# Performance work log

Measured on AMD Instinct MI355X. Metric: run time of the kernel, lower is better.

Reference implementation:

```python
"""One inference step (DEPTH layers) of a hybrid recurrent decoder trunk, run for a prompt group and a sample group that share the same parameters.

Per layer (pre-RMSNorm, plain residual adds):
  x += 0.5 * SwiGLU_1(RMSNorm(x))                          # first macaron half-step FFN
  h  = RMSNorm(x)
  [q | f | i | g | xr | yr | gA | gB] = h @ w_in           # ONE combined input projection
  branch A: HGRN2 gated linear recurrence (8 heads, state 128x128 per head), chunkwise causal form,
            per-head RMSNorm and silu output gate
  branch B: Griffin RG-LRU: width-4 causal depthwise conv -> RG-LRU (associative scan) * gelu(yr)
  m  = sigmoid(gA) * (oA @ w_a_up) + sigmoid(gB) * (oB @ w_b_up)   # per-channel sigmoid-gated merge
  x += m @ w_out                                           # ONE output projection
  x += 0.5 * SwiGLU_2(RMSNorm(x))                          # second macaron half-step FFN
Final RMSNorm.

Inputs:
  x_prompt   (BATCH, SEQ, D_MODEL)          new sequences, positions 0..SEQ-1
  x_sample   (DEC_BATCH, DEC_SEQ, D_MODEL)  new tokens at positions PAST_LEN..PAST_LEN+DEC_SEQ-1
  state_hgrn (DEPTH, DEC_BATCH, HGRN_HEADS, HGRN_DK, HGRN_DV)  HGRN2 matrix states after PAST_LEN tokens
  state_lru  (DEPTH, DEC_BATCH, LRU_WIDTH)                      RG-LRU hidden states
  state_conv (DEPTH, DEC_BATCH, CONV_W-1, LRU_WIDTH)            last 3 conv-input rows
  + weights (leading DEPTH axis per layer).
Output tuple:
  y_prompt        (BATCH, SEQ, D_MODEL)
  y_sample        (DEC_BATCH, DEC_SEQ, D_MODEL)
  new_hgrn_prompt (DEPTH, BATCH, HGRN_HEADS, HGRN_DK, HGRN_DV)
  new_lru_prompt  (DEPTH, BATCH, LRU_WIDTH)
  new_conv_prompt (DEPTH, BATCH, CONV_W-1, LRU_WIDTH)
  new_hgrn_sample (DEPTH, DEC_BATCH, HGRN_HEADS, HGRN_DK, HGRN_DV)
  new_lru_sample  (DEPTH, DEC_BATCH, LRU_WIDTH)
  new_conv_sample (DEPTH, DEC_BATCH, CONV_W-1, LRU_WIDTH)
"""
import jax, jax.numpy as jnp
from jax import lax
import numpy as np

D_MODEL = 1024
BATCH = 8
SEQ = 2048
DEPTH = 1
DEC_BATCH = 128
DEC_SEQ = 1

HGRN_HEADS = 8
HGRN_DK = 128
HGRN_F = HGRN_HEADS * HGRN_DK
HGRN_DV = D_MODEL // HGRN_HEADS
HGRN_V = HGRN_HEADS * HGRN_DV
HGRN_CHUNK = 64
LRU_WIDTH = D_MODEL
LRU_BLOCKS = 8
LRU_BW = LRU_WIDTH // LRU_BLOCKS
LRU_C = 8.0
CONV_W = 4
D_FF = 2816
EPS = 1e-6
IN_SPLITS = (HGRN_F, HGRN_F, HGRN_V, HGRN_V, LRU_WIDTH, LRU_WIDTH, D_MODEL, D_MODEL)
IN_WIDTH = HGRN_F * 2 + HGRN_V * 2 + LRU_WIDTH * 2 + D_MODEL * 2


def rmsnorm(x, g):
    xf = x.astype(jnp.float32)
    y = xf * lax.rsqrt(jnp.mean(xf * xf, axis=-1, keepdims=True) + EPS)
    return (y * g.astype(jnp.float32)).astype(x.dtype)


def swiglu(x, w_gate, w_up, w_down):
    return (jax.nn.silu(x @ w_gate) * (x @ w_up)) @ w_down


def hgrn2_chunked(q, logf, k, v, s0):
    """Per-token causal HGRN2 recurrence S_t = diag(f_t) S_{t-1} + k_t v_t^T, o_t = S_t^T q_t,
    evaluated in chunks. q, logf, k: (B,T,H,DK); v: (B,T,H,DV); s0: (B,H,DK,DV) float32.
    Padding rows use log f = 0 and k = 0, leaving the state unchanged."""
    B, T, H, DK = q.shape
    DV = v.shape[-1]
    C = min(HGRN_CHUNK, T)
    pad = (-T) % C
    nc = (T + pad) // C

    def prep(a):
        a = jnp.pad(a, ((0, 0), (0, pad), (0, 0), (0, 0)))
        return a.reshape(B, nc, C, H, a.shape[-1]).transpose(1, 0, 3, 2, 4)

    qc, gc, kc, vc = prep(q), prep(logf), prep(k), prep(v)
    mask = jnp.tril(jnp.ones((C, C), dtype=bool))

    def step(S, inp):
        qi, gi, ki, vi = inp
        b = jnp.cumsum(gi, axis=2)
        bl = b[:, :, -1:, :]
        qe = qi * jnp.exp(b)
        ke = ki * jnp.exp(-b)
        inter = jnp.einsum('bhck,bhkv->bhcv', qe, S)
        A = jnp.where(mask, jnp.einsum('bhck,bhsk->bhcs', qe, ke), 0.0)
        intra = jnp.einsum('bhcs,bhsv->bhcv', A, vi)
        S_new = jnp.exp(bl[:, :, 0, :])[..., None] * S + jnp.einsum(
            'bhsk,bhsv->bhkv', ki * jnp.exp(bl - b), vi)
        return S_new, inter + intra

    s_fin, o = lax.scan(step, s0, (qc, gc, kc, vc))
    o = o.transpose(1, 0, 3, 2, 4).reshape(B, nc * C, H, DV)[:, :T]
    return o, s_fin


def causal_conv(x, buf, w, b):
    """Depthwise causal conv of width CONV_W. x: (B,T,D), buf: (B,CONV_W-1,D) previous inputs."""
    T = x.shape[1]
    xc = jnp.concatenate([buf.astype(x.dtype), x], axis=1)
    out = b
    for j in range(CONV_W):
        out = out + xc[:, j:j + T] * w[j]
    return out, xc[:, -(CONV_W - 1):]


def block_diag(x, w, b):
    B, T, D = x.shape
    xb = x.reshape(B, T, LRU_BLOCKS, LRU_BW)
    return jnp.einsum('btnc,ncd->btnd', xb, w).reshape(B, T, D) + b


def rglru(x, r, i, lam, h0):
    """RG-LRU: h_t = a_t h_{t-1} + sqrt(1 - a_t^2) (i_t x_t), a_t = sigmoid(lam)^(c r_t). float32."""
    log_a = -LRU_C * r * jax.nn.softplus(-lam)
    a = jnp.exp(log_a)
    mult = jnp.sqrt(-jnp.expm1(2.0 * log_a))
    bterm = mult * (i * x)
    bterm = bterm.at[:, 0].add(a[:, 0] * h0)

    def combine(l, rr):
        a1, b1 = l
        a2, b2 = rr
        return a1 * a2, a2 * b1 + b2

    _, h = lax.associative_scan(combine, (a, bterm), axis=1)
    return h, h[:, -1]


def layer(x, s_hgrn, h_lru, c_conv, lb,
          n1, f1g, f1u, f1d, nmix, w_in, o_norm, conv_w, conv_b,
          w_a, b_a, w_x, b_x, lam, w_a_up, w_b_up, w_out, n3, f2g, f2u, f2d):
    f32 = jnp.float32
    B, T, _ = x.shape
    x = x + 0.5 * swiglu(rmsnorm(x, n1), f1g, f1u, f1d)
    h = rmsnorm(x, nmix)
    proj = h @ w_in
    idx = [int(v) for v in np.cumsum(IN_SPLITS)[:-1]]
    q, fpre, vin, gout, xr, yr, ga, gb = jnp.split(proj, idx, axis=-1)

    lbf = lb.astype(f32)
    f = lbf + (1.0 - lbf) * jax.nn.sigmoid(fpre.astype(f32))
    logf = jnp.log(f)
    kk = 1.0 - f
    qh = jax.nn.silu(q.astype(f32)).reshape(B, T, HGRN_HEADS, HGRN_DK)
    oA, s_new = hgrn2_chunked(qh, logf.reshape(B, T, HGRN_HEADS, HGRN_DK),
                              kk.reshape(B, T, HGRN_HEADS, HGRN_DK),
                              vin.astype(f32).reshape(B, T, HGRN_HEADS, HGRN_DV),
                              s_hgrn.astype(f32))
    oA = oA * lax.rsqrt(jnp.mean(oA * oA, axis=-1, keepdims=True) + EPS)
    oA = oA.reshape(B, T, HGRN_V) * o_norm.astype(f32) * jax.nn.silu(gout.astype(f32))
    oA = oA.astype(x.dtype)

    xc, c_new = causal_conv(xr, c_conv, conv_w, conv_b)
    r = jax.nn.sigmoid(block_diag(xc, w_a, b_a).astype(f32))
    ig = jax.nn.sigmoid(block_diag(xc, w_x, b_x).astype(f32))
    hs, h_new = rglru(xc.astype(f32), r, ig, lam.astype(f32), h_lru.astype(f32))
    oB = (hs.astype(x.dtype) * jax.nn.gelu(yr))

    m = jax.nn.sigmoid(ga) * (oA @ w_a_up) + jax.nn.sigmoid(gb) * (oB @ w_b_up)
    x = x + m @ w_out
    x = x + 0.5 * swiglu(rmsnorm(x, n3), f2g, f2u, f2d)
    return x, s_new, h_new, c_new


def setup_inputs(seed: int = 0) -> dict:
    key = jax.random.key(seed)
    ks = jax.random.split(key, 32)
    f32 = jnp.float32
    nrm = lambda k, shape, s: (jax.random.normal(k, shape, f32) * s)
    gain = lambda k, shape: 1.0 + 0.05 * jax.random.normal(k, shape, f32)
    u = jax.random.uniform(ks[20], (DEPTH, LRU_WIDTH), f32, 0.9, 0.999)
    sl = u ** (1.0 / LRU_C)
    lam = jnp.log(sl) - jnp.log1p(-sl)
    return {
        "x_prompt": nrm(ks[0], (BATCH, SEQ, D_MODEL), 1.0),
        "x_sample": nrm(ks[1], (DEC_BATCH, DEC_SEQ, D_MODEL), 1.0),
        "state_hgrn": nrm(ks[2], (DEPTH, DEC_BATCH, HGRN_HEADS, HGRN_DK, HGRN_DV), 0.5),
        "state_lru": nrm(ks[3], (DEPTH, DEC_BATCH, LRU_WIDTH), 0.5),
        "state_conv": nrm(ks[4], (DEPTH, DEC_BATCH, CONV_W - 1, LRU_WIDTH), 1.0),
        "ffn1_norm": gain(ks[5], (DEPTH, D_MODEL)),
        "ffn1_w_gate": nrm(ks[6], (DEPTH, D_MODEL, D_FF), D_MODEL ** -0.5),
        "ffn1_w_up": nrm(ks[7], (DEPTH, D_MODEL, D_FF), D_MODEL ** -0.5),
        "ffn1_w_down": nrm(ks[8], (DEPTH, D_FF, D_MODEL), D_FF ** -0.5),
        "mix_norm": gain(ks[9], (DEPTH, D_MODEL)),
        "w_in": nrm(ks[10], (DEPTH, D_MODEL, IN_WIDTH), D_MODEL ** -0.5),
        "hgrn_lower_bounds": nrm(ks[11], (DEPTH + 1, HGRN_F), 0.1),
        "hgrn_out_norm": gain(ks[12], (DEPTH, HGRN_V)),
        "conv_w": nrm(ks[13], (DEPTH, CONV_W, LRU_WIDTH), CONV_W ** -0.5),
        "conv_b": nrm(ks[14], (DEPTH, LRU_WIDTH), 0.01),
        "lru_w_a": nrm(ks[15], (DEPTH, LRU_BLOCKS, LRU_BW, LRU_BW), LRU_BW ** -0.5),
        "lru_b_a": nrm(ks[16], (DEPTH, LRU_WIDTH), 0.01),
        "lru_w_x": nrm(ks[17], (DEPTH, LRU_BLOCKS, LRU_BW, LRU_BW), LRU_BW ** -0.5),
        "lru_b_x": nrm(ks[18], (DEPTH, LRU_WIDTH), 0.01),
        "lru_lambda": lam,
        "w_a_up": nrm(ks[21], (DEPTH, HGRN_V, D_MODEL), HGRN_V ** -0.5),
        "w_b_up": nrm(ks[22], (DEPTH, LRU_WIDTH, D_MODEL), LRU_WIDTH ** -0.5),
        "w_out": nrm(ks[23], (DEPTH, D_MODEL, D_MODEL), D_MODEL ** -0.5),
        "ffn2_norm": gain(ks[24], (DEPTH, D_MODEL)),
        "ffn2_w_gate": nrm(ks[25], (DEPTH, D_MODEL, D_FF), D_MODEL ** -0.5),
        "ffn2_w_up": nrm(ks[26], (DEPTH, D_MODEL, D_FF), D_MODEL ** -0.5),
        "ffn2_w_down": nrm(ks[27], (DEPTH, D_FF, D_MODEL), D_FF ** -0.5),
        "final_norm": gain(ks[28], (D_MODEL,)),
    }


def reference(x_prompt, x_sample, state_hgrn, state_lru, state_conv,
              ffn1_norm, ffn1_w_gate, ffn1_w_up, ffn1_w_down, mix_norm, w_in,
              hgrn_lower_bounds, hgrn_out_norm, conv_w, conv_b,
              lru_w_a, lru_b_a, lru_w_x, lru_b_x, lru_lambda,
              w_a_up, w_b_up, w_out, ffn2_norm, ffn2_w_gate, ffn2_w_up, ffn2_w_down,
              final_norm):
    lb_all = jnp.cumsum(jax.nn.softmax(hgrn_lower_bounds.astype(jnp.float32), axis=0), axis=0)

    def run(x, s_in, h_in, c_in):
        s_out, h_out, c_out = [], [], []
        for l in range(DEPTH):
            x, s, h, c = layer(
                x, s_in[l], h_in[l], c_in[l], lb_all[l],
                ffn1_norm[l], ffn1_w_gate[l], ffn1_w_up[l], ffn1_w_down[l], mix_norm[l], w_in[l],
                hgrn_out_norm[l], conv_w[l], conv_b[l], lru_w_a[l], lru_b_a[l], lru_w_x[l], lru_b_x[l],
                lru_lambda[l], w_a_up[l], w_b_up[l], w_out[l],
                ffn2_norm[l], ffn2_w_gate[l], ffn2_w_up[l], ffn2_w_down[l])
            s_out.append(s)
            h_out.append(h)
            c_out.append(c)
        return rmsnorm(x, final_norm), jnp.stack(s_out), jnp.stack(h_out), jnp.stack(c_out)

    bp = x_prompt.shape[0]
    s0 = jnp.zeros((DEPTH, bp, HGRN_HEADS, HGRN_DK, HGRN_DV), jnp.float32)
    h0 = jnp.zeros((DEPTH, bp, LRU_WIDTH), jnp.float32)
    c0 = jnp.zeros((DEPTH, bp, CONV_W - 1, LRU_WIDTH), x_prompt.dtype)
    y_prompt, hgrn_p, lru_p, conv_p = run(x_prompt, s0, h0, c0)
    y_sample, hgrn_s, lru_s, conv_s = run(x_sample, state_hgrn, state_lru, state_conv)
    return (y_prompt, y_sample, hgrn_p, lru_p, conv_p, hgrn_s, lru_s, conv_s)
```

## Files before the change

### kernel.hip

```cpp
#include <hip/hip_runtime.h>
#include <hip/hip_cooperative_groups.h>
#include <cstdio>
namespace cg = cooperative_groups;

#define LAS __attribute__((address_space(3)))
typedef unsigned short u16;
typedef short bf16x8 __attribute__((ext_vector_type(8)));
typedef float f32x4 __attribute__((ext_vector_type(4)));
typedef unsigned u32x4 __attribute__((ext_vector_type(4)));
typedef unsigned u32x2 __attribute__((ext_vector_type(2)));

constexpr int TP = 16384, TS = 128, NTOK = TP + TS, DM = 1024, DFF = 2816, SEQ = 2048;
constexpr float EPSV = 1e-6f;
constexpr int LDS_BYTES = 147456;

constexpr size_t SLOT = (size_t)TP * DM * 2;
constexpr size_t SSLOT = (size_t)256 * DM * 2;
constexpr size_t WS_WGU = 0;
constexpr size_t WS_WD = WS_WGU + (size_t)5632 * 1024 * 2;
constexpr size_t WS_WIN = WS_WD + (size_t)1024 * 2816 * 2;
constexpr size_t WS_WBD = WS_WIN + (size_t)8192 * 1024 * 2;
constexpr size_t WS_WAUP = WS_WBD + (size_t)8 * 256 * 256 * 2;
constexpr size_t WS_WBUP = WS_WAUP + (size_t)1024 * 1024 * 2;
constexpr size_t WS_WOUT = WS_WBUP + (size_t)1024 * 1024 * 2;
constexpr size_t WS_X1 = WS_WOUT + (size_t)1024 * 1024 * 2;
constexpr size_t WS_HN = WS_X1 + (size_t)16640 * DM * 4;
constexpr size_t WS_R0 = WS_HN + SLOT;
constexpr size_t WS_R1 = WS_R0 + SLOT;
constexpr size_t WS_R2 = WS_R1 + SLOT;
constexpr size_t WS_SIDE = WS_R2 + SLOT;
constexpr size_t WS_ACTS = WS_SIDE + 11 * SSLOT;
constexpr size_t WS_BL = WS_ACTS + (size_t)256 * DFF * 2;
constexpr size_t WS_AGG = WS_BL + (size_t)2048 * 128 * 4;
constexpr size_t WS_LB = WS_AGG + (size_t)256 * 1024 * 8;
constexpr size_t WS_LC = WS_LB + 4096;
constexpr size_t WS_BAR = WS_LC + 4096;
constexpr size_t WS_END = WS_BAR + 16384;
static_assert(WS_END <= (size_t)268435456, "workspace too large");
constexpr size_t O_YP = 0, O_YS = 16777216, O_HP = 16908288, O_LP = 17956864, O_CP = 17965056, O_HS = 17989632, O_LS = 34766848, O_CS = 34897920;

struct Params { const float* in[28]; float* out; unsigned char* ws; };
struct B16 { u16* p; u16* s; };

typedef __bf16 bf16x2_t __attribute__((ext_vector_type(2)));
typedef float f32x2_t __attribute__((ext_vector_type(2)));
__device__ __forceinline__ unsigned pk(float lo, float hi) { const f32x2_t v = {lo, hi}; const bf16x2_t b = __builtin_convertvector(v, bf16x2_t); return __builtin_bit_cast(unsigned, b); }
__device__ __forceinline__ float blo(unsigned w) { return __uint_as_float(w << 16); }
__device__ __forceinline__ float bhi(unsigned w) { return __uint_as_float(w & 0xffff0000u); }
__device__ __forceinline__ float b2f(u16 b) { return __uint_as_float(((unsigned)b) << 16); }
__device__ __forceinline__ u16 f2b(float f) { return (u16)(pk(f, 0.f) & 0xffffu); }
__device__ __forceinline__ float sigm(float x) { return __builtin_amdgcn_rcpf(1.f + __builtin_amdgcn_exp2f(-1.4426950408889634f * x)); }
__device__ __forceinline__ float silu(float x) { return x * __builtin_amdgcn_rcpf(1.f + __builtin_amdgcn_exp2f(-1.4426950408889634f * x)); }
__device__ __forceinline__ float gelu_t(float x) { const float x2 = x * x; const float t = x2 * (-0.10294324f) + (-2.3022082f); return x * __builtin_amdgcn_rcpf(1.f + __builtin_amdgcn_exp2f(x * t)); }
__device__ __forceinline__ unsigned pkh(float lo, float hi) { const _Float16 a = (_Float16)lo, b = (_Float16)hi; return (unsigned)__builtin_bit_cast(u16, a) | ((unsigned)__builtin_bit_cast(u16, b) << 16); }
__device__ __forceinline__ float h2f(u16 h) { return (float)__builtin_bit_cast(_Float16, h); }
__device__ __forceinline__ u32x4 pack8(const float* o) { u32x4 r; r.x = pk(o[0], o[1]); r.y = pk(o[2], o[3]); r.z = pk(o[4], o[5]); r.w = pk(o[6], o[7]); return r; }
__device__ __forceinline__ void unpack8(u32x4 w, float* o) { o[0] = blo(w.x); o[1] = bhi(w.x); o[2] = blo(w.y); o[3] = bhi(w.y); o[4] = blo(w.z); o[5] = bhi(w.z); o[6] = blo(w.w); o[7] = bhi(w.w); }
template <class T> __device__ __forceinline__ T* asg(T* p) { return (T*)(__attribute__((address_space(1))) T*)p; }
__device__ __forceinline__ unsigned char* opq(unsigned char* p) { return p; }
__device__ __forceinline__ int opqv(int v) { asm volatile("" : "+v"(v)); return v; }
#define TIDX opqv((int)threadIdx.x)
struct F8 { f32x4 a, b; };
__device__ __forceinline__ F8 unpack8v(u32x4 w) { F8 r; r.a = (f32x4){blo(w.x), bhi(w.x), blo(w.y), bhi(w.y)}; r.b = (f32x4){blo(w.z), bhi(w.z), blo(w.w), bhi(w.w)}; return r; }
__device__ __forceinline__ u32x4 pack8v(f32x4 a, f32x4 b) { u32x4 r; r.x = pk(a.x, a.y); r.y = pk(a.z, a.w); r.z = pk(b.x, b.y); r.w = pk(b.z, b.w); return r; }
__device__ __forceinline__ u32x4 pack8h(f32x4 a, f32x4 b) { u32x4 r; r.x = pkh(a.x, a.y); r.y = pkh(a.z, a.w); r.z = pkh(b.x, b.y); r.w = pkh(b.z, b.w); return r; }
__device__ __forceinline__ f32x4 sig4(f32x4 v) { return (f32x4){sigm(v.x), sigm(v.y), sigm(v.z), sigm(v.w)}; }
__device__ __forceinline__ f32x4 silu4(f32x4 v) { return (f32x4){silu(v.x), silu(v.y), silu(v.z), silu(v.w)}; }
__device__ __forceinline__ f32x4 gelu4(f32x4 v) { return (f32x4){gelu_t(v.x), gelu_t(v.y), gelu_t(v.z), gelu_t(v.w)}; }
__device__ __forceinline__ f32x4 log4(f32x4 v) { return (f32x4){__logf(v.x), __logf(v.y), __logf(v.z), __logf(v.w)}; }
__device__ __forceinline__ u32x2 pk4(f32x4 v) { u32x2 o; o.x = pk(v.x, v.y); o.y = pk(v.z, v.w); return o; }
__device__ __forceinline__ f32x4 up4(u32x2 w) { return (f32x4){blo(w.x), bhi(w.x), blo(w.y), bhi(w.y)}; }
__device__ __forceinline__ float wave_sum(float v) {
#pragma unroll
    for (int o = 32; o >= 1; o >>= 1) v += __shfl_xor(v, o, 64);
    return v;
}

constexpr int BM = 256, BK = 64, HALF = 128, HTB = HALF * BK * 2;
__device__ __forceinline__ int lds_byte(int r, int c) { const int st = (r >> 4) * 2 + (c >> 5), rr = r & 15, cc = c & 31, ob = rr * 64 + cc * 2; return st * 1024 + (ob ^ (((ob >> 9) & 1) << 5)); }
__device__ __forceinline__ void stage_rc(int b, int& R, int& C) { const int st = b / 1024, sb = b % 1024, swz = sb ^ (((sb >> 9) & 1) << 5); R = (st >> 1) * 16 + swz / 64; C = (st & 1) * 32 + (swz % 64) / 2; }
__device__ __forceinline__ int perm32(int rho) { const int n = rho >> 4, i = rho & 15; return 8 * (i >> 2) + 4 * n + (i & 3); }

struct Unit { int pm, pn, sub; const char* a; const char* b; };

__device__ __forceinline__ bool tile_of(long L, int nM, int nN, int& pm, int& pn) {
    const int nwg = nM * nN; if (L >= nwg) return false;
    int wgid = (int)L; { const int q = nwg / 8, r = nwg % 8, xcd = wgid % 8, off = wgid / 8; wgid = (xcd < r ? xcd * (q + 1) : r * (q + 1) + (xcd - r) * q) + off; }
    const int nig = 8 * nN, gid = wgid / nig, fm = gid * 8, gsz = (nM - fm) < 8 ? (nM - fm) : 8;
    pm = fm + ((wgid % nig) % gsz); pn = (wgid % nig) / gsz; return true;
}

template <class Epi, class Sched>
__device__ __forceinline__ void gemm_phase(LAS unsigned char* lds, const int K, const int lda, const Sched& S, const Epi& E) {
    const int tid = TIDX, wid = __builtin_amdgcn_readfirstlane(tid >> 6), lane = tid & 63, wr = wid >> 2, wc = wid & 3, fr = lane & 15, fq = lane >> 4;
    const int nt = K / BK;
    unsigned voffA[2], voffB[2];
#pragma unroll
    for (int i = 0; i < 2; ++i) { int R, C; stage_rc(tid * 16 + i * 8192, R, C); const int Rb = Epi::PERM ? ((R & ~31) + perm32(R & 31)) : R;
        voffA[i] = (unsigned)(R * lda + C) * 2u; voffB[i] = (unsigned)(Rb * K + C) * 2u; }
    const size_t kstep = (size_t)(BK * 2);
    const size_t hstepA = (size_t)HALF * lda * 2, hstepB = (size_t)HALF * K * 2;
    const unsigned ldsw = (unsigned)wid * 1024u;
    const int aoff = lds_byte(wr * 64 + fr, fq * 8), boff = lds_byte(wc * 32 + fr, fq * 8);
#define G_SA(b, h) (((b) * 2 + (h)) * HTB)
#define G_SB(b, h) ((4 + (b) * 2 + (h)) * HTB)
#define G_STAGE(bufoff, gbase, voff) do { _Pragma("unroll") for (int _i = 0; _i < 2; ++_i) \
        __builtin_amdgcn_global_load_lds((const unsigned*)((const char*)(gbase) + (voff)[_i]), (LAS unsigned*)(lds + (bufoff) + ldsw + _i * 8192), 16, 0, 0); } while (0)
#define G_LDA(dst, b, h) do { _Pragma("unroll") for (int m = 0; m < 4; ++m) _Pragma("unroll") for (int k = 0; k < 2; ++k) dst[m][k] = *(const LAS bf16x8*)(lds + G_SA(b, h) + aoff + m * 2048 + k * 1024); } while (0)
#define G_LDB(dst, b, h) do { _Pragma("unroll") for (int n = 0; n < 2; ++n) _Pragma("unroll") for (int k = 0; k < 2; ++k) dst[n][k] = *(const LAS bf16x8*)(lds + G_SB(b, h) + boff + n * 2048 + k * 1024); } while (0)
#define G_MMA(ai, bj, At, Bt) do { __builtin_amdgcn_s_setprio(1); _Pragma("unroll") for (int m = 0; m < 4; ++m) _Pragma("unroll") for (int n = 0; n < 2; ++n) _Pragma("unroll") for (int k = 0; k < 2; ++k) \
        acc[ai][bj][m][n] = __builtin_amdgcn_mfma_f32_16x16x32_bf16(Bt[n][k], At[m][k], acc[ai][bj][m][n], 0, 0, 0); __builtin_amdgcn_s_setprio(0); } while (0)
#define G_WAIT_V(n) asm volatile("s_waitcnt vmcnt(" #n ")" ::: "memory")
#define G_WAIT_L(n) asm volatile("s_waitcnt lgkmcnt(" #n ")" ::: "memory")
#define G_BAR __builtin_amdgcn_s_barrier()
#define G_SCHED __builtin_amdgcn_sched_barrier(0)
    Unit cur, nxt; int ui = 0;
    if (!S.next(0, cur)) return;
    f32x4 acc[2][2][4][2];
#pragma unroll
    for (int a = 0; a < 2; ++a)
#pragma unroll
        for (int b = 0; b < 2; ++b)
#pragma unroll
            for (int m = 0; m < 4; ++m)
#pragma unroll
                for (int n = 0; n < 2; ++n) acc[a][b][m][n] = (f32x4){0.f, 0.f, 0.f, 0.f};
    bf16x8 At[4][2], B0[2][2], B1[2][2];
    const char* cA = cur.a; const char* cB = cur.b;
    G_STAGE(G_SB(0, 0), cB, voffB); G_STAGE(G_SA(0, 0), cA, voffA); G_STAGE(G_SB(0, 1), cB + hstepB, voffB); G_STAGE(G_SA(0, 1), cA + hstepA, voffA);
    if (wr == 1) G_BAR;
    G_WAIT_V(4); G_BAR;
    G_STAGE(G_SB(1, 0), cB + kstep, voffB); G_STAGE(G_SA(1, 0), cA + kstep, voffA); G_STAGE(G_SB(1, 1), cB + hstepB + kstep, voffB);
    G_WAIT_V(6); G_BAR;
    for (;;) {
        const bool has_next = S.next(ui + 1, nxt);
        const char* nA = has_next ? nxt.a : cA; const char* nB = has_next ? nxt.b : cB;
        for (int t = 0; t < nt; t += 2) {
            const bool last = (t == nt - 2);
            const char* a1 = cA + (size_t)(t + 1) * kstep;
            const char* a2 = last ? nA : cA + (size_t)(t + 2) * kstep; const char* b2 = last ? nB : cB + (size_t)(t + 2) * kstep;
            const char* a3 = a2 + kstep; const char* b3 = b2 + kstep;
            G_LDB(B0, 0, 0); G_SCHED; G_LDA(At, 0, 0); G_STAGE(G_SA(1, 1), a1 + hstepA, voffA);
            G_WAIT_L(8); G_BAR; G_WAIT_L(0); G_MMA(0, 0, At, B0); G_BAR; G_SCHED;
            G_LDB(B1, 0, 1); G_STAGE(G_SB(0, 0), b2, voffB);
            G_BAR; G_WAIT_L(0); G_MMA(0, 1, At, B1); G_BAR;
            G_LDA(At, 0, 1); G_STAGE(G_SA(0, 0), a2, voffA);
            G_BAR; G_WAIT_L(0); G_MMA(1, 0, At, B0); G_BAR; G_SCHED;
            G_STAGE(G_SB(0, 1), b2 + hstepB, voffB);
            G_WAIT_V(6); G_BAR; G_MMA(1, 1, At, B1); G_BAR;
            G_LDB(B0, 1, 0); G_SCHED; G_LDA(At, 1, 0); G_STAGE(G_SA(0, 1), a2 + hstepA, voffA);
            G_WAIT_L(8); G_BAR; G_WAIT_L(0); G_MMA(0, 0, At, B0); G_BAR; G_SCHED;
            G_LDB(B1, 1, 1); G_STAGE(G_SB(1, 0), b3, voffB);
            G_BAR; G_WAIT_L(0); G_MMA(0, 1, At, B1); G_BAR;
            G_LDA(At, 1, 1); G_STAGE(G_SA(1, 0), a3, voffA);
            G_BAR; G_WAIT_L(0); G_MMA(1, 0, At, B0); G_BAR; G_SCHED;
            G_STAGE(G_SB(1, 1), b3 + hstepB, voffB);
            G_WAIT_V(6); G_BAR; G_MMA(1, 1, At, B1); G_BAR;
        }
        E(acc, cur, wr, wc, fr, fq);
        if (!has_next) break;
#pragma unroll
        for (int a = 0; a < 2; ++a)
#pragma unroll
            for (int b = 0; b < 2; ++b)
#pragma unroll
                for (int m = 0; m < 4; ++m)
#pragma unroll
                    for (int n = 0; n < 2; ++n) acc[a][b][m][n] = (f32x4){0.f, 0.f, 0.f, 0.f};
        cur = nxt; cA = nA; cB = nB; ++ui;
    }
    G_WAIT_V(0);
    if (wr == 0) G_BAR;
    G_BAR;
#undef G_SA
#undef G_SB
#undef G_STAGE
#undef G_LDA
#undef G_LDB
#undef G_MMA
#undef G_WAIT_V
#undef G_WAIT_L
#undef G_BAR
#undef G_SCHED
}

struct SchedLim {
    const u16* Ap; const u16* As; const u16* Bt; int lda, K, nN, G, c; int lim;
    __device__ __forceinline__ bool next(int i, Unit& u) const {
        int pm, pn; if (i >= lim || !tile_of((long)(i & 1) * G + c, 64, nN, pm, pn)) return false;
        u.pm = pm; u.pn = pn; u.sub = 0;
        u.a = (const char*)(Ap + (size_t)pm * 256 * lda);
        u.b = (const char*)(Bt + (size_t)pn * 256 * K); return true;
    }
};
struct SchedSimple {
    const u16* Ap; const u16* As; const u16* Bt; int lda, K, nN, G, c; int acol_per_pn;
    __device__ __forceinline__ bool next(int i, Unit& u) const {
        int pm, pn; if (!tile_of((long)i * G + c, 64, nN, pm, pn)) return false;
        u.pm = pm; u.pn = pn; u.sub = 0;
        u.a = (const char*)((pm < 64 ? Ap + (size_t)pm * 256 * lda : As) + (size_t)(pn >> 1) * acol_per_pn);
        u.b = (const char*)(Bt + (size_t)pn * 256 * K); return true;
    }
};
struct SchedMerge {
    B16 hn, oa, ob; const u16* Win; const u16* Waup; const u16* Wbup; int G, c;
    __device__ __forceinline__ bool next(int i, Unit& u) const {
        int pm, pn; if (!tile_of((long)(i >> 2) * G + c, 64, 4, pm, pn)) return false;
        const int sub = i & 3; u.pm = pm; u.pn = pn; u.sub = sub;
        const unsigned long long m1 = (sub == 1) ? ~0ull : 0ull, m3 = (sub == 3) ? ~0ull : 0ull, m0 = ~(m1 | m3);
        const u16* abp = (const u16*)(((unsigned long long)oa.p & m1) | ((unsigned long long)ob.p & m3) | ((unsigned long long)hn.p & m0));
        const u16* abs_ = (const u16*)(((unsigned long long)oa.s & m1) | ((unsigned long long)ob.s & m3) | ((unsigned long long)hn.s & m0));
        const u16* bb = (const u16*)(((unsigned long long)Waup & m1) | ((unsigned long long)Wbup & m3) | ((unsigned long long)(Win + (size_t)(sub == 0 ? 6144 : 7168) * DM) & m0));
        u.a = (const char*)(pm < 64 ? abp + (size_t)pm * 256 * DM : abs_);
        u.b = (const char*)(bb + (size_t)pn * 256 * DM); return true;
    }
};

struct EpiGU {
    static constexpr bool PERM = true; B16 act;
    __device__ __forceinline__ void operator()(const f32x4 (&acc)[2][2][4][2], const Unit& u, int wr, int wc, int fr, int fq) const {
        u16* base = (u.pm < 64 ? act.p + (size_t)u.pm * 256 * DFF : act.s) + u.pn * 128 + wc * 32 + 8 * fq;
#pragma unroll
        for (int ai = 0; ai < 2; ++ai)
#pragma unroll
            for (int m = 0; m < 4; ++m) {
                const int rt = ai * 128 + wr * 64 + m * 16 + fr; float o[8];
#pragma unroll
                for (int n = 0; n < 2; ++n)
#pragma unroll
                    for (int j = 0; j < 4; ++j) o[n * 4 + j] = silu(acc[ai][0][m][n][j]) * acc[ai][1][m][n][j];
                *(u32x4*)(base + (size_t)rt * DFF) = pack8(o);
            }
    }
};
template <bool R16> struct EpiResT {
    static constexpr bool PERM = true; const void* rp; u16* out; float scale;
    __device__ __forceinline__ void operator()(const f32x4 (&acc)[2][2][4][2], const Unit& u, int wr, int wc, int fr, int fq) const {
        const size_t o0 = (size_t)(u.pm * 256 + wr * 64 + fr) * DM + u.pn * 256 + wc * 32 + 8 * fq;
#pragma unroll
        for (int ai = 0; ai < 2; ++ai)
#pragma unroll
            for (int m = 0; m < 4; ++m) {
#pragma unroll
                for (int bj = 0; bj < 2; ++bj) { const size_t off = o0 + (size_t)(ai * 128 + m * 16) * DM + bj * 128;
                    f32x4 r0, r1;
                    if (R16) { const F8 rv = unpack8v(*(const u32x4*)((const u16*)rp + off)); r0 = rv.a; r1 = rv.b; }
                    else { r0 = *(const f32x4*)((const float*)rp + off); r1 = *(const f32x4*)((const float*)rp + off + 4); }
                    *(u32x4*)(out + off) = pack8v(r0 + scale * acc[ai][bj][m][0], r1 + scale * acc[ai][bj][m][1]); }
                asm volatile("" ::: "memory");
            }
    }
};
template <int MODE> __device__ __forceinline__ void ina_store(u16* base, const f32x4 (&acc)[2][2][4][2], const float* lbp) {
#pragma unroll
    for (int bj = 0; bj < 2; ++bj) {
        f32x4 l0 = (f32x4){0.f, 0.f, 0.f, 0.f}, l1 = l0;
        (void)lbp; (void)l0; (void)l1;
#pragma unroll
        for (int ai = 0; ai < 2; ++ai)
#pragma unroll
            for (int m = 0; m < 4; ++m) {
                u16* d = base + (size_t)(ai * 128 + m * 16) * DM + bj * 128;
                if (MODE == 1) *(u32x4*)d = pack8h(acc[ai][bj][m][0], acc[ai][bj][m][1]);
                else *(u32x4*)d = pack8v(acc[ai][bj][m][0], acc[ai][bj][m][1]);
            }
    }
}
struct EpiInA {
    static constexpr bool PERM = true; B16 qs, lf, v, gs; const float* lbv;
    __device__ __forceinline__ void operator()(const f32x4 (&acc)[2][2][4][2], const Unit& u, int wr, int wc, int fr, int fq) const {
        const int seg = u.pn >> 2, cs = (u.pn & 3) * 256 + wc * 32 + 8 * fq;
        const size_t ro = cs + (size_t)(wr * 64 + fr) * DM; const size_t po = (size_t)u.pm * 256 * DM; const bool pr = u.pm < 64;
        if (seg == 0) { u16* qp = qs.p; u16* qsm = qs.s; ina_store<0>((pr ? qp + po : qsm) + ro, acc, lbv); }
        else if (seg == 1) { u16* qp = lf.p; u16* qsm = lf.s; ina_store<1>((pr ? qp + po : qsm) + ro, acc, lbv + cs); }
        else if (seg == 2) { u16* qp = v.p; u16* qsm = v.s; ina_store<2>((pr ? qp + po : qsm) + ro, acc, lbv); }
        else { u16* qp = gs.p; u16* qsm = gs.s; ina_store<0>((pr ? qp + po : qsm) + ro, acc, lbv); }
    }
};
struct EpiNull { static constexpr bool PERM = true; float* sink;
    __device__ __forceinline__ void operator()(const f32x4 (&acc)[2][2][4][2], const Unit& u, int wr, int wc, int fr, int fq) const {
        float t = 0.f;
#pragma unroll
        for (int ai = 0; ai < 2; ++ai)
#pragma unroll
            for (int bj = 0; bj < 2; ++bj)
#pragma unroll
                for (int m = 0; m < 4; ++m)
#pragma unroll
                    for (int n = 0; n < 2; ++n) t += acc[ai][bj][m][n].x + acc[ai][bj][m][n].y + acc[ai][bj][m][n].z + acc[ai][bj][m][n].w;
        if (t == 12345.678f) sink[0] = t;
    }
};
struct EpiInBP {
    static constexpr bool PERM = true; u16* dst; int ldp;
    __device__ __forceinline__ void operator()(const f32x4 (&acc)[2][2][4][2], const Unit& u, int wr, int wc, int fr, int fq) const {
        const int seg = u.pn >> 2, cs = (u.pn & 3) * 256 + wc * 32 + 8 * fq;
        u16* base = dst + (size_t)u.pm * 256 * ldp + cs + (size_t)(wr * 64 + fr) * ldp;
        if (seg == 0) {
#pragma unroll
            for (int ai = 0; ai < 2; ++ai)
#pragma unroll
                for (int m = 0; m < 4; ++m)
#pragma unroll
                    for (int bj = 0; bj < 2; ++bj) *(u32x4*)(base + (size_t)(ai * 128 + m * 16) * ldp + bj * 128) = pack8v(acc[ai][bj][m][0], acc[ai][bj][m][1]);
        } else {
#pragma unroll
            for (int ai = 0; ai < 2; ++ai)
#pragma unroll
                for (int m = 0; m < 4; ++m)
#pragma unroll
                    for (int bj = 0; bj < 2; ++bj) *(u32x4*)(base + (size_t)(ai * 128 + m * 16) * ldp + bj * 128) = pack8v(gelu4(acc[ai][bj][m][0]), gelu4(acc[ai][bj][m][1]));
        }
    }
};
struct EpiInB {
    static constexpr bool PERM = true; B16 xr, yg;
    __device__ __forceinline__ void operator()(const f32x4 (&acc)[2][2][4][2], const Unit& u, int wr, int wc, int fr, int fq) const {
        const int seg = u.pn >> 2, cs = (u.pn & 3) * 256 + wc * 32 + 8 * fq;
        u16* base = (u.pm < 64 ? (seg == 0 ? +xr.p : +yg.p) + (size_t)u.pm * 256 * DM : (seg == 0 ? +xr.s : +yg.s)) + cs + (size_t)(wr * 64 + fr) * DM;
        if (seg == 0) {
#pragma unroll
            for (int ai = 0; ai < 2; ++ai)
#pragma unroll
                for (int m = 0; m < 4; ++m)
#pragma unroll
                    for (int bj = 0; bj < 2; ++bj) *(u32x4*)(base + (size_t)(ai * 128 + m * 16) * DM + bj * 128) = pack8v(acc[ai][bj][m][0], acc[ai][bj][m][1]);
        } else {
#pragma unroll
            for (int ai = 0; ai < 2; ++ai)
#pragma unroll
                for (int m = 0; m < 4; ++m)
#pragma unroll
                    for (int bj = 0; bj < 2; ++bj) *(u32x4*)(base + (size_t)(ai * 128 + m * 16) * DM + bj * 128) = pack8v(acc[ai][bj][m][0], acc[ai][bj][m][1]);
        }
    }
};
__device__ __forceinline__ f32x4 nexpm1_4(f32x4 x) { const f32x4 p = 1.f + x * (0.5f + x * (0.16666667f + x * (0.041666668f + x * (0.008333334f + x * 0.0013888889f)))); return -x * p; }
__device__ __forceinline__ f32x4 sqrt4(f32x4 v) { return (f32x4){sqrtf(fmaxf(v.x, 0.f)), sqrtf(fmaxf(v.y, 0.f)), sqrtf(fmaxf(v.z, 0.f)), sqrtf(fmaxf(v.w, 0.f))}; }
struct EpiBD {
    static constexpr bool PERM = true; B16 xc, bt; const float* ba; const float* bx; const float* lc;
    __device__ __forceinline__ void operator()(const f32x4 (&acc)[2][2][4][2], const Unit& u, int wr, int wc, int fr, int fq) const {
        const int ch = u.pn * 128 + wc * 32 + 8 * fq;
        u16* xb = (u.pm < 64 ? xc.p + (size_t)u.pm * 256 * DM : xc.s) + ch + (size_t)(wr * 64 + fr) * DM; u16* bb = (u.pm < 64 ? bt.p + (size_t)u.pm * 256 * DM : bt.s) + ch + (size_t)(wr * 64 + fr) * DM;
#pragma unroll
        for (int n = 0; n < 2; ++n) {
            const f32x4 cba = *(const f32x4*)(ba + ch + 4 * n), cbx = *(const f32x4*)(bx + ch + 4 * n), cl = *(const f32x4*)(lc + ch + 4 * n);
#pragma unroll
            for (int ai = 0; ai < 2; ++ai)
#pragma unroll
                for (int m = 0; m < 4; ++m) {
                    const size_t off = (size_t)(ai * 128 + m * 16) * DM + 4 * n;
                    const u32x2 xw = *(const u32x2*)(xb + off); const f32x4 xv = (f32x4){blo(xw.x), bhi(xw.x), blo(xw.y), bhi(xw.y)};
                    const f32x4 r = sig4(acc[ai][0][m][n] + cba), ig = sig4(acc[ai][1][m][n] + cbx);
                    const f32x4 la = r * cl; const f32x4 bo = sqrt4(nexpm1_4(2.f * la)) * ig * xv;
                    u32x2 o1, o2; o1.x = pk(la.x, la.y); o1.y = pk(la.z, la.w); o2.x = pk(bo.x, bo.y); o2.y = pk(bo.z, bo.w);
                    *(u32x2*)(xb + off) = o1; *(u32x2*)(bb + off) = o2;
                    if (m & 1) asm volatile("" ::: "memory");
                }
        }
    }
};
struct EpiMerge {
    static constexpr bool PERM = true; B16 gt, ta, mb;
    __device__ __forceinline__ void operator()(const f32x4 (&acc)[2][2][4][2], const Unit& u, int wr, int wc, int fr, int fq) const {
        const size_t ro = ((u.pm < 64) ? (size_t)u.pm * 256 * DM : 0) + u.pn * 256 + wc * 32 + 8 * fq + (size_t)(wr * 64 + fr) * DM;
        u16* g = (u.pm < 64 ? +gt.p : +gt.s) + ro; u16* t = (u.pm < 64 ? +ta.p : +ta.s) + ro; u16* mo = (u.pm < 64 ? +mb.p : +mb.s) + ro;
        const int sub = u.sub;
        if (sub == 0 || sub == 2) {
#pragma unroll
            for (int ai = 0; ai < 2; ++ai)
#pragma unroll
                for (int m = 0; m < 4; ++m)
#pragma unroll
                    for (int bj = 0; bj < 2; ++bj) *(u32x4*)(g + (size_t)(ai * 128 + m * 16) * DM + bj * 128) = pack8v(sig4(acc[ai][bj][m][0]), sig4(acc[ai][bj][m][1]));
        } else if (sub == 1) {
#pragma unroll
            for (int ai = 0; ai < 2; ++ai)
#pragma unroll
                for (int m = 0; m < 4; ++m)
#pragma unroll
                    for (int bj = 0; bj < 2; ++bj) { const size_t off = (size_t)(ai * 128 + m * 16) * DM + bj * 128; const F8 gv = unpack8v(*(const u32x4*)(g + off));
                        *(u32x4*)(t + off) = pack8v(gv.a * acc[ai][bj][m][0], gv.b * acc[ai][bj][m][1]); if (bj) asm volatile("" ::: "memory"); }
        } else {
#pragma unroll
            for (int ai = 0; ai < 2; ++ai)
#pragma unroll
                for (int m = 0; m < 4; ++m)
#pragma unroll
                    for (int bj = 0; bj < 2; ++bj) { const size_t off = (size_t)(ai * 128 + m * 16) * DM + bj * 128; const F8 gv = unpack8v(*(const u32x4*)(g + off)), tv = unpack8v(*(const u32x4*)(t + off));
                        *(u32x4*)(mo + off) = pack8v(tv.a + gv.a * acc[ai][bj][m][0], tv.b + gv.b * acc[ai][bj][m][1]); if (bj) asm volatile("" ::: "memory"); }
        }
    }
};

__device__ __forceinline__ void tconv_tile(const float* src, int N, int K, int kt, int nt, u16* dst, int mode, float* tile) {
    const int tid = TIDX;
    const int c4 = (tid & 15) * 4;
#pragma unroll
    for (int p = 0; p < 2; ++p) { const int r = (tid >> 4) + 32 * p; const f32x4 v = *(const f32x4*)(src + (size_t)(kt * 64 + r) * N + nt * 64 + c4);
        tile[r * 65 + c4] = v.x; tile[r * 65 + c4 + 1] = v.y; tile[r * 65 + c4 + 2] = v.z; tile[r * 65 + c4 + 3] = v.w; }
    __syncthreads();
    const int n = tid >> 3, k8 = (tid & 7) * 8; float f[8];
#pragma unroll
    for (int j = 0; j < 8; ++j) f[j] = tile[(k8 + j) * 65 + n];
    const int ng = nt * 64 + n; const int drow = mode == 0 ? ng : ((ng >> 7) * 256 + (mode == 2 ? 128 : 0) + (ng & 127));
    *(u32x4*)(dst + (size_t)drow * K + kt * 64 + k8) = pack8(f);
    __syncthreads();
}
__device__ __forceinline__ void conv_matrix(const float* src, int K, int N, u16* dst, int mode, int t, float* tile) {
    const int ntn = N / 64; tconv_tile(src, N, K, t / ntn, t % ntn, dst, mode, tile);
}
template <bool S16>
__device__ __forceinline__ void norm_rows(const void* sp, const void* ss, const float* gain, B16 dst) {
    const int lane = TIDX & 63, gw = blockIdx.x * 8 + (TIDX >> 6), nw = gridDim.x * 8;
    f32x4 g[4];
#pragma unroll
    for (int i = 0; i < 4; ++i) g[i] = *(const f32x4*)(gain + i * 256 + lane * 4);
    for (int row = gw; row < NTOK; row += nw) {
        f32x4 v[4]; float s = 0.f;
        if (S16) { const u16* src = row < TP ? (const u16*)sp + (size_t)row * DM : (const u16*)ss + (size_t)(row - TP) * DM;
#pragma unroll
            for (int i = 0; i < 4; ++i) v[i] = up4(*(const u32x2*)(src + i * 256 + lane * 4)); }
        else { const float* src = row < TP ? (const float*)sp + (size_t)row * DM : (const float*)ss + (size_t)(row - TP) * DM;
#pragma unroll
            for (int i = 0; i < 4; ++i) v[i] = *(const f32x4*)(src + i * 256 + lane * 4); }
#pragma unroll
        for (int i = 0; i < 4; ++i) s += v[i].x * v[i].x + v[i].y * v[i].y + v[i].z * v[i].z + v[i].w * v[i].w;
        s = wave_sum(s); const float rs = rsqrtf(s * (1.f / DM) + EPSV);
        u16* d = (row < TP ? dst.p + (size_t)row * DM : dst.s + (size_t)(row - TP) * DM);
#pragma unroll
        for (int i = 0; i < 4; ++i) { u32x2 w; w.x = pk(v[i].x * rs * g[i].x, v[i].y * rs * g[i].y); w.y = pk(v[i].z * rs * g[i].z, v[i].w * rs * g[i].w); *(u32x2*)(d + i * 256 + lane * 4) = w; }
    }
}
__device__ __forceinline__ void final_norm(const u16* x, const float* gain, float* yp, float* ys) {
    const int lane = TIDX & 63, gw = blockIdx.x * 8 + (TIDX >> 6), nw = gridDim.x * 8;
    f32x4 g[4];
#pragma unroll
    for (int i = 0; i < 4; ++i) g[i] = *(const f32x4*)(gain + i * 256 + lane * 4);
    for (int row = gw; row < NTOK; row += nw) {
        const u16* src = x + (size_t)row * DM;
        f32x4 v[4]; float s = 0.f;
#pragma unroll
        for (int i = 0; i < 4; ++i) { v[i] = up4(*(const u32x2*)(src + i * 256 + lane * 4)); s += v[i].x * v[i].x + v[i].y * v[i].y + v[i].z * v[i].z + v[i].w * v[i].w; }
        s = wave_sum(s); const float rs = rsqrtf(s * (1.f / DM) + EPSV);
        float* d = row < TP ? yp + (size_t)row * DM : ys + (size_t)(row - TP) * DM;
#pragma unroll
        for (int i = 0; i < 4; ++i) *(f32x4*)(d + i * 256 + lane * 4) = v[i] * rs * g[i];
    }
}

constexpr int L_BL = 0, L_TOT = 32768, L_RED = 34816, L_QE = 35328, L_KE = 52736, L_VT = 70144, L_AM = 88576, L_ST = 97792;
constexpr int QS_ = 136, VS_ = 72;

__device__ __forceinline__ void load_lf_chunk(const u16* lfp, int row0, int h, float* bL, const float* lbv) {
    const int tid = TIDX, r = tid >> 3, seg = tid & 7;
    float lb[16];
#pragma unroll
    for (int i = 0; i < 4; ++i) { const f32x4 t = *(const f32x4*)(lbv + h * 128 + seg * 16 + 4 * i); lb[4 * i] = t.x; lb[4 * i + 1] = t.y; lb[4 * i + 2] = t.z; lb[4 * i + 3] = t.w; }
    const u16* p = lfp + (size_t)(row0 + r) * DM + h * 128 + seg * 16;
    const u32x4 w0 = *(const u32x4*)p, w1 = *(const u32x4*)(p + 8);
    float* d = bL + r * 128 + seg * 16;
    const unsigned ws[8] = {w0.x, w0.y, w0.z, w0.w, w1.x, w1.y, w1.z, w1.w};
#pragma unroll
    for (int i = 0; i < 8; ++i) { const float p0 = h2f((u16)(ws[i] & 0xffffu)), p1 = h2f((u16)(ws[i] >> 16));
        d[2 * i] = __logf(lb[2 * i] + (1.f - lb[2 * i]) * sigm(p0)); d[2 * i + 1] = __logf(lb[2 * i + 1] + (1.f - lb[2 * i + 1]) * sigm(p1)); }
}
__device__ __forceinline__ void load_vT(const u16* vp, int row0, int h, u16* vT) {
    const int tid = TIDX, s = tid >> 3, seg = tid & 7;
    const u16* p = vp + (size_t)(row0 + s) * DM + h * 128 + seg * 16;
    const u32x4 w0 = *(const u32x4*)p, w1 = *(const u32x4*)(p + 8);
    const unsigned ws[8] = {w0.x, w0.y, w0.z, w0.w, w1.x, w1.y, w1.z, w1.w};
#pragma unroll
    for (int i = 0; i < 8; ++i) { vT[(seg * 16 + 2 * i) * VS_ + s] = (u16)(ws[i] & 0xffffu); vT[(seg * 16 + 2 * i + 1) * VS_ + s] = (u16)(ws[i] >> 16); }
}

__device__ __forceinline__ void hgrn_h1(const Params& P, unsigned char* sm) {
    float* bL = (float*)(sm + L_BL); float* tot = (float*)(sm + L_TOT); u16* kdT = (u16*)(sm + L_QE); u16* vT = (u16*)(sm + L_VT);
    const u16* lfp = (const u16*)(P.ws + WS_R1); const u16* vp = (const u16*)(P.ws + WS_R2);
    u16* Sb = (u16*)(P.out + O_HS); float* BLg = (float*)(P.ws + WS_BL);
    const int tid = TIDX, lane = tid & 63, w = tid >> 6, fr = lane & 15, fq = lane >> 4;
    for (int item = blockIdx.x; item < 2048; item += gridDim.x) {
        const int h = item & 7, c = (item >> 3) & 31, b = item >> 8; const int row0 = b * SEQ + c * 64;
        const int sidx = (b * 8 + h) * 32 + c;
        load_lf_chunk(lfp, row0, h, bL, (const float*)(P.ws + WS_LB)); load_vT(vp, row0, h, vT);
        __syncthreads();
        const int col = tid & 127, part = tid >> 7; float lf[16]; float run = 0.f;
#pragma unroll
        for (int i = 0; i < 16; ++i) { lf[i] = bL[(part * 16 + i) * 128 + col]; run += lf[i]; }
        tot[part * 128 + col] = run;
        __syncthreads();
        float off = 0.f, bl = 0.f;
#pragma unroll
        for (int p = 0; p < 4; ++p) { const float t = tot[p * 128 + col]; bl += t; if (p < part) off += t; }
        if (part == 0) BLg[(size_t)sidx * 128 + col] = bl;
        float bc = off;
#pragma unroll
        for (int i = 0; i < 16; ++i) { bc += lf[i]; const float kd = (1.f - __expf(lf[i])) * __expf(bl - bc); kdT[col * VS_ + part * 16 + i] = f2b(kd); }
        __syncthreads();
        bf16x8 av[2];
#pragma unroll
        for (int ks = 0; ks < 2; ++ks) av[ks] = *(const bf16x8*)(vT + (16 * w + fr) * VS_ + ks * 32 + 8 * fq);
        u16* so = Sb + (size_t)sidx * 16384 + (16 * w + fr) * 128 + 4 * fq;
#pragma unroll
        for (int nt = 0; nt < 8; ++nt) {
            f32x4 acc = (f32x4){0.f, 0.f, 0.f, 0.f};
#pragma unroll
            for (int ks = 0; ks < 2; ++ks) { const bf16x8 bk = *(const bf16x8*)(kdT + (16 * nt + fr) * VS_ + ks * 32 + 8 * fq); acc = __builtin_amdgcn_mfma_f32_16x16x32_bf16(bk, av[ks], acc, 0, 0, 0); }
            u32x2 o; o.x = pk(acc.x, acc.y); o.y = pk(acc.z, acc.w); *(u32x2*)(so + 16 * nt) = o;
        }
        __syncthreads();
    }
}
__device__ __forceinline__ void hgrn_h2(const Params& P) {
    u16* Sb = (u16*)(P.out + O_HS); const float* BLg = (const float*)(P.ws + WS_BL); float* hp = P.out + O_HP;
    for (int g = blockIdx.x * 512 + TIDX; g < 64 * 2048; g += gridDim.x * 512) {
        const int bh = g >> 11, e = (g & 2047) * 8, dv = e >> 7, dk = e & 127;
        float S[8];
#pragma unroll
        for (int j = 0; j < 8; ++j) S[j] = 0.f;
        u16* sp = Sb + (size_t)bh * 32 * 16384 + e; const float* blp = BLg + (size_t)bh * 32 * 128 + dk;
#pragma unroll 4
        for (int c = 0; c < 32; ++c) {
            const u32x4 lw = *(const u32x4*)(sp + (size_t)c * 16384); const f32x4 d0 = *(const f32x4*)(blp + c * 128), d1 = *(const f32x4*)(blp + c * 128 + 4);
            float sl[8]; unpack8(lw, sl);
            *(u32x4*)(sp + (size_t)c * 16384) = pack8(S);
            const float dd[8] = {d0.x, d0.y, d0.z, d0.w, d1.x, d1.y, d1.z, d1.w};
#pragma unroll
            for (int j = 0; j < 8; ++j) S[j] = __expf(dd[j]) * S[j] + sl[j];
        }
        float* o = hp + (size_t)bh * 16384 + dv;
#pragma unroll
        for (int j = 0; j < 8; ++j) o[(size_t)(dk + j) * 128] = S[j];
    }
}
__device__ __forceinline__ void hgrn_h3(const Params& P, unsigned char* sm, u16* dstp) {
    float* bL = (float*)(sm + L_BL); float* tot = (float*)(sm + L_TOT); float* red = (float*)(sm + L_RED);
    u16* qe = (u16*)(sm + L_QE); u16* ke = (u16*)(sm + L_KE); u16* vT = (u16*)(sm + L_VT); u16* Am = (u16*)(sm + L_AM); u16* ST = (u16*)(sm + L_ST);
    const u16* qsp = (const u16*)(P.ws + WS_R0); const u16* lfp = (const u16*)(P.ws + WS_R1); const u16* vp = (const u16*)(P.ws + WS_R2);
    u16* gsp = (u16*)(P.out + O_YP);
    const u16* Sb = (const u16*)(P.out + O_HS); const float* onorm = P.in[12];
    const int tid = TIDX, lane = tid & 63, w = tid >> 6, fr = lane & 15, fq = lane >> 4;
    for (int item = blockIdx.x; item < 2048; item += gridDim.x) {
        const int h = item & 7, c = (item >> 3) & 31, b = item >> 8; const int row0 = b * SEQ + c * 64;
        const int sidx = (b * 8 + h) * 32 + c;
        load_lf_chunk(lfp, row0, h, bL, (const float*)(P.ws + WS_LB)); load_vT(vp, row0, h, vT);
        { const u16* sp = Sb + (size_t)sidx * 16384;
#pragma unroll
          for (int p = 0; p < 4; ++p) { const int idx = tid + 512 * p, dv = idx >> 4, k8 = (idx & 15) * 8; *(u32x4*)(ST + dv * QS_ + k8) = *(const u32x4*)(sp + dv * 128 + k8); } }
        __syncthreads();
        const int col = tid & 127, part = tid >> 7; float lf[16]; float run = 0.f;
#pragma unroll
        for (int i = 0; i < 16; ++i) { lf[i] = bL[(part * 16 + i) * 128 + col]; run += lf[i]; }
        tot[part * 128 + col] = run;
        __syncthreads();
        float off = 0.f;
#pragma unroll
        for (int p = 0; p < 4; ++p) { const float t = tot[p * 128 + col]; if (p < part) off += t; }
        float bc = off; const u16* qp = qsp + (size_t)(row0 + part * 16) * DM + h * 128 + col;
#pragma unroll
        for (int i = 0; i < 16; ++i) { bc += lf[i]; const float q = silu(b2f(qp[(size_t)i * DM]));
            qe[(part * 16 + i) * QS_ + col] = f2b(q * __expf(bc)); ke[(part * 16 + i) * QS_ + col] = f2b((1.f - __expf(lf[i])) * __expf(-bc)); }
        __syncthreads();
        {
            const int mt = w & 3;
            bf16x8 aq[4];
#pragma unroll
            for (int ks = 0; ks < 4; ++ks) aq[ks] = *(const bf16x8*)(qe + (16 * mt + fr) * QS_ + ks * 32 + 8 * fq);
#pragma unroll
            for (int t = 0; t < 2; ++t) { const int nt = (w >> 2) * 2 + t; f32x4 acc = (f32x4){0.f, 0.f, 0.f, 0.f};
#pragma unroll
                for (int ks = 0; ks < 4; ++ks) { const bf16x8 bk = *(const bf16x8*)(ke + (16 * nt + fr) * QS_ + ks * 32 + 8 * fq); acc = __builtin_amdgcn_mfma_f32_16x16x32_bf16(bk, aq[ks], acc, 0, 0, 0); }
                const int cr = 16 * mt + fr, s0 = 16 * nt + 4 * fq;
                u32x2 o; o.x = pk(cr >= s0 ? acc.x : 0.f, cr >= s0 + 1 ? acc.y : 0.f); o.y = pk(cr >= s0 + 2 ? acc.z : 0.f, cr >= s0 + 3 ? acc.w : 0.f);
                *(u32x2*)(Am + cr * VS_ + s0) = o; }
        }
        __syncthreads();
        {
            const int mt = w & 3, nh = w >> 2;
            bf16x8 aq[4], aa[2];
#pragma unroll
            for (int ks = 0; ks < 4; ++ks) aq[ks] = *(const bf16x8*)(qe + (16 * mt + fr) * QS_ + ks * 32 + 8 * fq);
#pragma unroll
            for (int ks = 0; ks < 2; ++ks) aa[ks] = *(const bf16x8*)(Am + (16 * mt + fr) * VS_ + ks * 32 + 8 * fq);
            f32x4 acc[4]; float ssq = 0.f;
#pragma unroll
            for (int t = 0; t < 4; ++t) { const int dt = nh * 4 + t; acc[t] = (f32x4){0.f, 0.f, 0.f, 0.f};
#pragma unroll
                for (int ks = 0; ks < 4; ++ks) { const bf16x8 bk = *(const bf16x8*)(ST + (16 * dt + fr) * QS_ + ks * 32 + 8 * fq); acc[t] = __builtin_amdgcn_mfma_f32_16x16x32_bf16(bk, aq[ks], acc[t], 0, 0, 0); }
#pragma unroll
                for (int ks = 0; ks < 2; ++ks) { const bf16x8 bk = *(const bf16x8*)(vT + (16 * dt + fr) * VS_ + ks * 32 + 8 * fq); acc[t] = __builtin_amdgcn_mfma_f32_16x16x32_bf16(bk, aa[ks], acc[t], 0, 0, 0); }
                ssq += acc[t].x * acc[t].x + acc[t].y * acc[t].y + acc[t].z * acc[t].z + acc[t].w * acc[t].w; }
            ssq += __shfl_xor(ssq, 16, 64); ssq += __shfl_xor(ssq, 32, 64);
            if (fq == 0) red[(16 * mt + fr) * 2 + nh] = ssq;
            __syncthreads();
            const int cr = 16 * mt + fr; const float rinv = rsqrtf((red[cr * 2] + red[cr * 2 + 1]) * (1.f / 128.f) + EPSV);
            u16* gp = gsp + (size_t)(row0 + cr) * DM + h * 128;
#pragma unroll
            for (int t = 0; t < 4; ++t) { const int dv = 16 * (nh * 4 + t) + 4 * fq; const u32x2 gw = *(const u32x2*)(gp + dv); const f32x4 on = *(const f32x4*)(onorm + h * 128 + dv);
                u32x2 o; o.x = pk(acc[t].x * rinv * on.x * silu(blo(gw.x)), acc[t].y * rinv * on.y * silu(bhi(gw.x))); o.y = pk(acc[t].z * rinv * on.z * silu(blo(gw.y)), acc[t].w * rinv * on.w * silu(bhi(gw.y)));
                *(u32x2*)(dstp + (size_t)(row0 + cr) * DM + h * 128 + dv) = o; }
        }
        __syncthreads();
    }
}
__device__ __forceinline__ void hgrn_sample(const Params& P, unsigned char* sm, u16* gdst) {
    float* red = (float*)sm;
    float* sq = red + 16 * 128;
    float* sf = sq + 128; float* sk = sf + 128; float* sv = sk + 128; float* so = sv + 128; float* sr = so + 128;
    const u16* qss = (const u16*)(P.ws + WS_SIDE + 1 * SSLOT); const u16* lfs = (const u16*)(P.ws + WS_SIDE + 2 * SSLOT); const u16* vs = (const u16*)(P.ws + WS_SIDE + 3 * SSLOT);
    u16* gss = (u16*)(P.ws + WS_SIDE + 4 * SSLOT);
    const float* S0 = P.in[2]; float* Sn = P.out + O_HS; const float* onorm = P.in[12];
    const int tid = TIDX;
    for (int item = blockIdx.x; item < 1024; item += gridDim.x) {
        const int b = item >> 3, h = item & 7;
        if (tid < 128) { const int c = h * 128 + tid; const float lbc = ((const float*)(P.ws + WS_LB))[c]; const float f = lbc + (1.f - lbc) * sigm(h2f(lfs[(size_t)b * DM + c]));
            sq[tid] = silu(b2f(qss[(size_t)b * DM + c])); sf[tid] = f; sk[tid] = 1.f - f; sv[tid] = b2f(vs[(size_t)b * DM + c]); }
        __syncthreads();
        const int dv4 = (tid & 31) * 4, dkg = tid >> 5;
        const f32x4 vv = *(const f32x4*)(sv + dv4); f32x4 oacc = (f32x4){0.f, 0.f, 0.f, 0.f};
        const size_t base = ((size_t)(b * 8 + h)) * 16384;
#pragma unroll
        for (int i = 0; i < 8; ++i) { const int dk = dkg * 8 + i; const f32x4 s0 = *(const f32x4*)(S0 + base + dk * 128 + dv4);
            const f32x4 sn = sf[dk] * s0 + sk[dk] * vv; *(f32x4*)(Sn + base + dk * 128 + dv4) = sn; oacc += sq[dk] * sn; }
        *(f32x4*)(red + dkg * 128 + dv4) = oacc;
        __syncthreads();
        if (tid < 128) { float o = 0.f;
#pragma unroll
            for (int g = 0; g < 16; ++g) o += red[g * 128 + tid];
            so[tid] = o; const float s2 = wave_sum(o * o); if ((tid & 63) == 0) sr[tid >> 6] = s2; }
        __syncthreads();
        if (tid < 128) { const float rinv = rsqrtf((sr[0] + sr[1]) * (1.f / 128.f) + EPSV); const int c = h * 128 + tid;
            const float g = silu(b2f(gss[(size_t)b * DM + c])); gdst[(size_t)b * DM + c] = f2b(so[tid] * rinv * onorm[c] * g); }
        __syncthreads();
    }
}
__device__ __forceinline__ void conv_phase(const Params& P) {
    const u16* xrp = (const u16*)(P.ws + WS_R0); const u16* xrs = (const u16*)(P.ws + WS_SIDE + 5 * SSLOT);
    u16* xcp = (u16*)(P.ws + WS_R2); u16* xcs = (u16*)(P.ws + WS_SIDE + 7 * SSLOT);
    const float* cw = P.in[13]; const float* cb = P.in[14]; const float* sc = P.in[4];
    float* cpo = P.out + O_CP; float* cso = P.out + O_CS;
    const int tid = TIDX, ch = (tid & 127) * 8;
    float w0[8], w1[8], w2[8], w3[8], bb[8];
#pragma unroll
    for (int j = 0; j < 8; ++j) { w0[j] = cw[ch + j]; w1[j] = cw[1024 + ch + j]; w2[j] = cw[2048 + ch + j]; w3[j] = cw[3072 + ch + j]; bb[j] = cb[ch + j]; }
    for (int rg = blockIdx.x; rg < NTOK / 4; rg += gridDim.x) {
        const int row = rg * 4 + (tid >> 7);
        float x0[8], x1[8], x2[8], x3[8];
        if (row < TP) {
            const int t = row & (SEQ - 1); const u16* p = xrp + (size_t)row * DM + ch;
            unpack8(*(const u32x4*)p, x0);
            if (t >= 1) unpack8(*(const u32x4*)(p - DM), x1); else { for (int j = 0; j < 8; ++j) x1[j] = 0.f; }
            if (t >= 2) unpack8(*(const u32x4*)(p - 2 * DM), x2); else { for (int j = 0; j < 8; ++j) x2[j] = 0.f; }
            if (t >= 3) unpack8(*(const u32x4*)(p - 3 * DM), x3); else { for (int j = 0; j < 8; ++j) x3[j] = 0.f; }
            if (t >= SEQ - 3) { float* o = cpo + ((size_t)(row >> 11) * 3 + (t - (SEQ - 3))) * DM + ch; *(f32x4*)o = (f32x4){x0[0], x0[1], x0[2], x0[3]}; *(f32x4*)(o + 4) = (f32x4){x0[4], x0[5], x0[6], x0[7]}; }
        } else {
            const int b = row - TP; unpack8(*(const u32x4*)(xrs + (size_t)b * DM + ch), x0);
            const float* s = sc + (size_t)b * 3 * DM + ch;
#pragma unroll
            for (int j = 0; j < 8; ++j) { x3[j] = s[j]; x2[j] = s[DM + j]; x1[j] = s[2 * DM + j]; }
            float* o = cso + (size_t)b * 3 * DM + ch;
#pragma unroll
            for (int j = 0; j < 8; ++j) { o[j] = x2[j]; o[DM + j] = x1[j]; o[2 * DM + j] = x0[j]; }
        }
        float y[8];
#pragma unroll
        for (int j = 0; j < 8; ++j) y[j] = bb[j] + w3[j] * x0[j] + w2[j] * x1[j] + w1[j] * x2[j] + w0[j] * x3[j];
        u16* d = row < TP ? xcp + (size_t)row * DM + ch : xcs + (size_t)(row - TP) * DM + ch;
        *(u32x4*)d = pack8(y);
    }
}
__device__ __forceinline__ void lru_pass1(const Params& P) {
    const unsigned* la = (const unsigned*)(P.ws + WS_R2); const unsigned* bt = (const unsigned*)(P.ws + WS_R0); f32x4* agg = (f32x4*)(P.ws + WS_AGG);
    const int cp = TIDX;
    for (int item = blockIdx.x; item < 256; item += gridDim.x) {
        const size_t r0 = (size_t)item * 64;
        float P0 = 1.f, P1 = 1.f, H0 = 0.f, H1 = 0.f;
#pragma unroll 8
        for (int r = 0; r < 64; ++r) { const unsigned lw = la[(r0 + r) * 512 + cp], bw = bt[(r0 + r) * 512 + cp];
            const float a0 = __expf(blo(lw)), a1 = __expf(bhi(lw)); H0 = a0 * H0 + blo(bw); H1 = a1 * H1 + bhi(bw); P0 *= a0; P1 *= a1; }
        agg[(size_t)item * 512 + cp] = (f32x4){P0, H0, P1, H1};
    }
}
__device__ __forceinline__ void lru_pass2(const Params& P, unsigned* ydst, bool dummy) {
    const unsigned* la = (const unsigned*)(P.ws + WS_R2); const unsigned* bt = (const unsigned*)(P.ws + WS_R0); unsigned* yg = (unsigned*)(P.ws + WS_R1); const f32x4* agg = (const f32x4*)(P.ws + WS_AGG);
    float* lpo = P.out + O_LP;
    const int cp = TIDX;
    for (int item = blockIdx.x; item < 256; item += gridDim.x) {
        const int b = item >> 5, c = item & 31; const size_t r0 = (size_t)item * 64;
        float h0 = 0.f, h1 = 0.f;
        for (int cc = 0; cc < c; ++cc) { const f32x4 g = agg[(size_t)(b * 32 + cc) * 512 + cp]; h0 = g.x * h0 + g.y; h1 = g.z * h1 + g.w; }
#pragma unroll 8
        for (int r = 0; r < 64; ++r) { const size_t ix = (r0 + r) * 512 + cp; const unsigned lw = la[ix], bw = bt[ix], yw = yg[ix];
            h0 = __expf(blo(lw)) * h0 + blo(bw); h1 = __expf(bhi(lw)) * h1 + bhi(bw); ydst[ix] = pk(h0 * gelu_t(blo(yw)), h1 * gelu_t(bhi(yw))); }
        if (c == 31) { lpo[b * DM + 2 * cp] = h0; lpo[b * DM + 2 * cp + 1] = h1; }
    }
    if (dummy) return;
    const unsigned* las = (const unsigned*)(P.ws + WS_SIDE + 8 * SSLOT); const unsigned* bts = (const unsigned*)(P.ws + WS_SIDE + 5 * SSLOT); unsigned* ygs = (unsigned*)(P.ws + WS_SIDE + 6 * SSLOT);
    const float* hl = P.in[3]; float* lso = P.out + O_LS;
    for (int b = blockIdx.x; b < TS; b += gridDim.x) {
        const size_t ix = (size_t)b * 512 + cp; const unsigned lw = las[ix], bw = bts[ix], yw = ygs[ix];
        const float h0 = __expf(blo(lw)) * hl[b * DM + 2 * cp] + blo(bw), h1 = __expf(bhi(lw)) * hl[b * DM + 2 * cp + 1] + bhi(bw);
        ygs[ix] = pk(h0 * gelu_t(blo(yw)), h1 * gelu_t(bhi(yw))); lso[b * DM + 2 * cp] = h0; lso[b * DM + 2 * cp + 1] = h1;
    }
}


__device__ __forceinline__ f32x4 sk_acc(const u16* Ap, const u16* Bp, int K) {
    f32x4 acc = (f32x4){0.f, 0.f, 0.f, 0.f};
#pragma unroll
    for (int k0 = 0; k0 < 128; k0 += 32) { const bf16x8 a = *(const bf16x8*)(Ap + k0), b = *(const bf16x8*)(Bp + k0); acc = __builtin_amdgcn_mfma_f32_16x16x32_bf16(b, a, acc, 0, 0, 0); }
    return acc;
}
template <int KS, int RT, int CH>
__device__ __forceinline__ f32x4 sk_ks(const u16* A  , int lda, const u16* Brow, float* red, int w, int fr, int fq, int lane) {
    __builtin_amdgcn_sched_barrier(0);
    const int kb = w * KS * 32 + 8 * fq;
    f32x4 acc[RT];
#pragma unroll
    for (int mt = 0; mt < RT; ++mt) acc[mt] = (f32x4){0.f, 0.f, 0.f, 0.f};
    const u16* ap = A + (size_t)fr * lda + kb; const u16* bp = Brow + kb;
#pragma unroll
    for (int c0 = 0; c0 < KS; c0 += CH) {
        bf16x8 bfr[CH], afr[CH][RT];
#pragma unroll
        for (int s = 0; s < CH; ++s) if (c0 + s < KS) {
            bfr[s] = *(const bf16x8*)(bp + (c0 + s) * 32);
#pragma unroll
            for (int mt = 0; mt < RT; ++mt) afr[s][mt] = *(const bf16x8*)(ap + (size_t)(16 * mt) * lda + (c0 + s) * 32);
        }
#pragma unroll
        for (int s = 0; s < CH; ++s) if (c0 + s < KS) {
#pragma unroll
            for (int mt = 0; mt < RT; ++mt) acc[mt] = __builtin_amdgcn_mfma_f32_16x16x32_bf16(bfr[s], afr[s][mt], acc[mt], 0, 0, 0);
        }
        asm volatile("" ::: "memory");
    }
#pragma unroll
    for (int mt = 0; mt < RT; ++mt) *(f32x4*)(red + (size_t)((w * RT + mt) * 64 + lane) * 4) = acc[mt];
    __syncthreads();
    f32x4 r = (f32x4){0.f, 0.f, 0.f, 0.f};
    if (w < RT) {
#pragma unroll
        for (int ww = 0; ww < 8; ++ww) r += *(const f32x4*)(red + (size_t)((ww * RT + w) * 64 + lane) * 4);
    }
    __syncthreads();
    __builtin_amdgcn_sched_barrier(0);
    return r;
}
#define SK_SETUP const int tid = TIDX, lane = tid & 63, w = tid >> 6, fr = lane & 15, fq = lane >> 4;
#define SK_LOOP(ni) for (int it = (int)gridDim.x - 1 - (int)blockIdx.x; it < (ni); it += (int)gridDim.x)
__device__ __forceinline__ void sk_gu(const u16* hn_s, const u16* Wgu, u16* act_s, float* red) {
    SK_SETUP
    SK_LOOP(176) { const int f0 = it * 16, br = (f0 >> 7) * 256 + (f0 & 127), r = 16 * w + fr;
        const f32x4 g = sk_ks<4, 8, 4>(hn_s, DM, Wgu + (size_t)(br + fr) * DM, red, w, fr, fq, lane);
        const f32x4 u = sk_ks<4, 8, 4>(hn_s, DM, Wgu + (size_t)(br + 128 + fr) * DM, red, w, fr, fq, lane);
        *(u32x2*)(act_s + (size_t)r * DFF + f0 + 4 * fq) = pk4(silu4(g) * u); }
}
template <int KS, bool R16>
__device__ __forceinline__ void sk_res(const u16* a_s, const u16* Bt, const void* resid, u16* out, float scale, float* red) {
    SK_SETUP
    SK_LOOP(256) { const int n0 = (it >> 2) * 16, rg = it & 3, r = rg * 32 + 16 * w + fr;
        const f32x4 a = sk_ks<KS, 2, KS>(a_s + (size_t)(rg * 32) * (256 * KS), 256 * KS, Bt + (size_t)(n0 + fr) * (256 * KS), red, w, fr, fq, lane);
        if (w < 2) { const size_t off = (size_t)r * DM + n0 + 4 * fq;
            const f32x4 rv = R16 ? up4(*(const u32x2*)((const u16*)resid + off)) : *(const f32x4*)((const float*)resid + off);
            *(u32x2*)(out + off) = pk4(rv + scale * a); } }
}
__device__ __forceinline__ void sk_ina(const u16* hn_s, const u16* Win, u16* qs, u16* lf, u16* vv, u16* gs, const float* lbv, float* red) {
    SK_SETUP
    SK_LOOP(256) { const int n0 = it * 16, seg = n0 >> 10, c = (n0 & 1023) + 4 * fq, r = 16 * w + fr;
        const f32x4 a = sk_ks<4, 8, 4>(hn_s, DM, Win + (size_t)(n0 + fr) * DM, red, w, fr, fq, lane);
        if (seg == 0) *(u32x2*)(qs + (size_t)r * DM + c) = pk4(a);
        else if (seg == 1) { u32x2 o; o.x = pkh(a.x, a.y); o.y = pkh(a.z, a.w); *(u32x2*)(lf + (size_t)r * DM + c) = o; }
        else if (seg == 2) *(u32x2*)(vv + (size_t)r * DM + c) = pk4(a);
        else *(u32x2*)(gs + (size_t)r * DM + c) = pk4(a); }
}
__device__ __forceinline__ void sk_inb(const u16* hn_s, const u16* Win, u16* xr, u16* yg, float* red) {
    SK_SETUP
    SK_LOOP(256) { const int n0 = (it >> 1) * 16, rg = it & 1, seg = n0 >> 10, c = (n0 & 1023) + 4 * fq, r = rg * 64 + 16 * w + fr;
        const f32x4 a = sk_ks<4, 4, 4>(hn_s + (size_t)(rg * 64) * DM, DM, Win + (size_t)(4096 + n0 + fr) * DM, red, w, fr, fq, lane);
        if (w < 4) { if (seg == 0) *(u32x2*)(xr + (size_t)r * DM + c) = pk4(a); else *(u32x2*)(yg + (size_t)r * DM + c) = pk4(a); } }
}
__device__ __forceinline__ void sk_bd(const u16* xc_s, const u16* Wbd, const float* ba, const float* bx, const float* lc, u16* la_s, u16* bt_s) {
    SK_SETUP
    SK_LOOP(64) { const int ch0 = it * 16, n = ch0 >> 7, d0 = ch0 & 127, c = ch0 + 4 * fq, r = 16 * w + fr;
        const u16* ap = xc_s + (size_t)r * DM + n * 128 + 8 * fq;
        const f32x4 pa = sk_acc(ap, Wbd + ((size_t)(n * 256 + d0 + fr) * 256 + (n & 1) * 128) + 8 * fq, 128);
        const f32x4 px = sk_acc(ap, Wbd + ((size_t)(n * 256 + 128 + d0 + fr) * 256 + (n & 1) * 128) + 8 * fq, 128);
        const f32x4 rr = sig4(pa + *(const f32x4*)(ba + c)), ig = sig4(px + *(const f32x4*)(bx + c)); const f32x4 la = rr * *(const f32x4*)(lc + c);
        const f32x4 xv = up4(*(const u32x2*)(xc_s + (size_t)r * DM + c));
        *(u32x2*)(la_s + (size_t)r * DM + c) = pk4(la); *(u32x2*)(bt_s + (size_t)r * DM + c) = pk4(sqrt4(nexpm1_4(2.f * la)) * ig * xv); }
}
__device__ __forceinline__ void sk_merge(const u16* hn_s, const u16* oa_s, const u16* ob_s, const u16* Win, const u16* Waup, const u16* Wbup, u16* mb_s, float* red) {
    SK_SETUP
    SK_LOOP(256) { const int n0 = (it >> 2) * 16, rg = it & 3, r = rg * 32 + 16 * w + fr; const size_t bo = (size_t)(n0 + fr) * DM, ao = (size_t)(rg * 32) * DM;
        const f32x4 g1 = sk_ks<4, 2, 4>(hn_s + ao, DM, Win + (size_t)6144 * DM + bo, red, w, fr, fq, lane), a = sk_ks<4, 2, 4>(oa_s + ao, DM, Waup + bo, red, w, fr, fq, lane);
        const f32x4 g2 = sk_ks<4, 2, 4>(hn_s + ao, DM, Win + (size_t)7168 * DM + bo, red, w, fr, fq, lane), b = sk_ks<4, 2, 4>(ob_s + ao, DM, Wbup + bo, red, w, fr, fq, lane);
        if (w < 2) *(u32x2*)(mb_s + (size_t)r * DM + n0 + 4 * fq) = pk4(sig4(g1) * a + sig4(g2) * b); }
}

#define XB_TMO      128
#define XB_XCNT(j)  (256  + 64 * (j))
#define XB_XSUB(j)  (1280 + 64 * (j))
#define XB_XGEN(j)  (2304 + 64 * (j))
#define XB_TOP      3328
#define XB_TOPGEN   3392
#define XCD_BAR_WORDS 3456
#define XB_SPIN_CAP (1u << 18)
__device__ __forceinline__ unsigned xb_ld(unsigned* p)              { return __hip_atomic_load(p, __ATOMIC_RELAXED, __HIP_MEMORY_SCOPE_AGENT); }
__device__ __forceinline__ unsigned xb_add(unsigned* p, unsigned v) { return __hip_atomic_fetch_add(p, v, __ATOMIC_RELAXED, __HIP_MEMORY_SCOPE_AGENT); }
__device__ __forceinline__ unsigned xb_xcc_id() { return (unsigned)__builtin_amdgcn_s_getreg((3 << 11) | 20) & 0xFu; }
#define XB_SPIN(cond, bar) do { unsigned _sp = 0; while (cond) { __builtin_amdgcn_s_sleep(1); \
    if ((++_sp & 255u) == 0u) { if (xb_ld(&(bar)[XB_TMO])) break; if (_sp > XB_SPIN_CAP) { atomicAdd(&(bar)[XB_TMO], 1u); break; } } } } while (0)
struct XcdBarrier { unsigned* bar; unsigned x; volatile LAS unsigned* st; };
__device__ __forceinline__ XcdBarrier xcd_barrier_post(unsigned* bar, volatile LAS unsigned* st) {
    XcdBarrier b; b.bar = bar; b.x = xb_xcc_id(); b.st = st;
    if (threadIdx.x == 0) (void)xb_add(&bar[XB_XCNT(b.x)], 1u);
    return b;
}
__device__ __forceinline__ void xcd_barrier_complete(unsigned* bar, unsigned x, unsigned& nloc, unsigned& nx) {
    const unsigned G = gridDim.x * gridDim.y * gridDim.z;
    unsigned sum, cnt, mine, sp = 0u;
    for (;;) {
        sum = 0u; cnt = 0u; mine = 0u;
#pragma unroll
        for (unsigned j = 0; j < 16; ++j) { const unsigned c = xb_ld(&bar[XB_XCNT(j)]); sum += c; cnt += (c > 0u) ? 1u : 0u; mine = (j == x) ? c : mine; }
        if (sum == G) break;
        __builtin_amdgcn_s_sleep(1);
        if ((++sp & 255u) == 0u) { if (xb_ld(&bar[XB_TMO])) break; if (sp > XB_SPIN_CAP) { atomicAdd(&bar[XB_TMO], 1u); break; } }
    }
    nloc = mine > 0u ? mine : 1u; nx = cnt > 0u ? cnt : 1u;
}
__device__ __forceinline__ void xcd_barrier(const XcdBarrier& b) {
    asm volatile("s_waitcnt vmcnt(0)" ::: "memory");
    __syncthreads();
    if (threadIdx.x == 0) {
        unsigned* bar = b.bar;
        __builtin_amdgcn_s_waitcnt(0);
        unsigned nloc = b.st[0], nx = b.st[1];
        if (nloc == 0u) { xcd_barrier_complete(bar, b.x, nloc, nx); b.st[0] = nloc; b.st[1] = nx; }
        const unsigned old = xb_add(&bar[XB_XSUB(b.x)], 1u);
        const unsigned gen = old / nloc;
        if (old + 1u == (gen + 1u) * nloc) {
            __builtin_amdgcn_fence(__ATOMIC_RELEASE, "agent");
            asm volatile("s_waitcnt vmcnt(0)" ::: "memory");
            const unsigned og = xb_add(&bar[XB_TOP], 1u);
            const unsigned tg = og / nx;
            if (og + 1u == (tg + 1u) * nx) xb_add(&bar[XB_TOPGEN], 1u);
            else XB_SPIN(xb_ld(&bar[XB_TOPGEN]) == tg, bar);
            __builtin_amdgcn_fence(__ATOMIC_ACQUIRE, "agent");
            xb_add(&bar[XB_XGEN(b.x)], 1u);
            asm volatile("s_waitcnt vmcnt(0)" ::: "memory");
        } else {
            XB_SPIN(xb_ld(&bar[XB_XGEN(b.x)]) == gen, bar);
            __builtin_amdgcn_fence(__ATOMIC_ACQUIRE, "agent");
            asm volatile("s_waitcnt vmcnt(0)" ::: "memory");
        }
    }
    __syncthreads();
}

#define GSYNC() xcd_barrier(xbar)
#define GSYNC_CG() do { asm volatile("s_waitcnt vmcnt(0) lgkmcnt(0)" ::: "memory"); grid.sync(); } while (0)
#ifndef PROBE
#define PROBE 0
#endif
#ifndef STOP_AT
#define STOP_AT 99
#endif
__device__ __forceinline__ void dumpcp(const unsigned char* src, unsigned char* dst, size_t bytes) {
    for (size_t i = ((size_t)blockIdx.x * 512 + threadIdx.x) * 16; i < bytes; i += (size_t)gridDim.x * 512 * 16) *(u32x4*)(dst + i) = *(const u32x4*)(src + i);
}
#define STOPCHK(n) do { if (STOP_AT == (n)) { if ((n) == 4) { dumpcp(P.ws + WS_R0, (unsigned char*)(P.out + O_HS), 2 * SLOT); dumpcp(P.ws + WS_R2, (unsigned char*)P.out + SLOT, SLOT); }  if ((n) == 2 || (n) == 14) { DEF_PTRS final_norm(X1, P.in[27], P.out + O_YP, P.out + O_YS); } return; } } while (0)
#define DEF_PTRS \
    unsigned char* ws = opq(P.ws); unsigned char* ob = opq((unsigned char*)P.out); (void)ob; \
    u16* Wgu = (u16*)(ws + WS_WGU); u16* Wd = (u16*)(ws + WS_WD); u16* Win = (u16*)(ws + WS_WIN); u16* Wbd = (u16*)(ws + WS_WBD); \
    u16* Waup = (u16*)(ws + WS_WAUP); u16* Wbup = (u16*)(ws + WS_WBUP); u16* Wout = (u16*)(ws + WS_WOUT); \
    u16* X1 = (u16*)(ws + WS_X1); float* LBv = (float*)(ws + WS_LB); float* LCv = (float*)(ws + WS_LC); \
    const B16 HN = {(u16*)(ws + WS_HN), (u16*)(ws + WS_SIDE + 0 * SSLOT)}; \
    const B16 QS = {(u16*)(ws + WS_R0), (u16*)(ws + WS_SIDE + 1 * SSLOT)}; \
    const B16 LF = {(u16*)(ws + WS_R1), (u16*)(ws + WS_SIDE + 2 * SSLOT)}; \
    const B16 VV = {(u16*)(ws + WS_R2), (u16*)(ws + WS_SIDE + 3 * SSLOT)}; \
    const B16 GS = {(u16*)(ob + O_YP * 4), (u16*)(ws + WS_SIDE + 4 * SSLOT)}; \
    const B16 XR = {(u16*)(ws + WS_R0), (u16*)(ws + WS_SIDE + 5 * SSLOT)}; \
    const B16 YG = {(u16*)(ws + WS_R1), (u16*)(ws + WS_SIDE + 6 * SSLOT)}; \
    const B16 XC = {(u16*)(ws + WS_R2), (u16*)(ws + WS_SIDE + 7 * SSLOT)}; \
    const B16 TA = {(u16*)(ws + WS_R0), (u16*)(ws + WS_SIDE + 8 * SSLOT)}; \
    const B16 GT = {(u16*)(ws + WS_R2), (u16*)(ws + WS_SIDE + 9 * SSLOT)}; \
    const B16 MB = {(u16*)(ob + O_YP * 4) + (size_t)TP * DM, (u16*)(ws + WS_SIDE + 10 * SSLOT)}; \
    const B16 ACT = {(u16*)(ws + WS_R0), (u16*)(ws + WS_ACTS)}; \
    (void)Wgu; (void)Wd; (void)Win; (void)Wbd; (void)Waup; (void)Wbup; (void)Wout; (void)X1; (void)LBv; (void)LCv; \
    (void)HN; (void)QS; (void)LF; (void)VV; (void)GS; (void)XR; (void)YG; (void)XC; (void)TA; (void)GT; (void)MB; (void)ACT;

__global__ void __launch_bounds__(512, 2) mega(const float* i0, const float* i1, const float* i2, const float* i3, const float* i4, const float* i5, const float* i6, const float* i7, const float* i8, const float* i9, const float* i10, const float* i11, const float* i12, const float* i13, const float* i14, const float* i15, const float* i16, const float* i17, const float* i18, const float* i19, const float* i20, const float* i21, const float* i22, const float* i23, const float* i24, const float* i25, const float* i26, const float* i27, float* outp, unsigned char* wsp) {
    Params P;
    P.in[0] = i0; P.in[1] = i1; P.in[2] = i2; P.in[3] = i3; P.in[4] = i4; P.in[5] = i5; P.in[6] = i6; P.in[7] = i7; P.in[8] = i8; P.in[9] = i9; P.in[10] = i10; P.in[11] = i11; P.in[12] = i12; P.in[13] = i13; P.in[14] = i14; P.in[15] = i15; P.in[16] = i16; P.in[17] = i17; P.in[18] = i18; P.in[19] = i19; P.in[20] = i20; P.in[21] = i21; P.in[22] = i22; P.in[23] = i23; P.in[24] = i24; P.in[25] = i25; P.in[26] = i26; P.in[27] = i27;
    P.out = outp; P.ws = wsp;
    extern __shared__ __attribute__((aligned(16))) unsigned char shm[];
    cg::grid_group grid = cg::this_grid();
    LAS unsigned char* lds = (LAS unsigned char*)shm;
    const int G = gridDim.x, cblk = blockIdx.x;
    volatile LAS unsigned* xst = (volatile LAS unsigned*)(lds + (LDS_BYTES - 16));
    if (threadIdx.x == 0) { xst[0] = 0u; xst[1] = 0u; xst[2] = 0u; xst[3] = 0u; }
    __syncthreads();
    const XcdBarrier xbar = xcd_barrier_post((unsigned*)(P.ws + WS_BAR), xst);

    {
        DEF_PTRS
        float* tile = (float*)shm;
        for (int rep = 0; rep < (PROBE == 7 ? 2 : 1); ++rep)
        for (int t = cblk; t < 4928; t += G) {
            if (t < 704) conv_matrix(P.in[6], 1024, 2816, Wgu, 1, t, tile);
            else if (t < 1408) conv_matrix(P.in[7], 1024, 2816, Wgu, 2, t - 704, tile);
            else if (t < 2112) conv_matrix(P.in[8], 2816, 1024, Wd, 0, t - 1408, tile);
            else if (t < 4160) conv_matrix(P.in[10], 1024, 8192, Win, 0, t - 2112, tile);
            else if (t < 4416) conv_matrix(P.in[20], 1024, 1024, Waup, 0, t - 4160, tile);
            else if (t < 4672) conv_matrix(P.in[21], 1024, 1024, Wbup, 0, t - 4416, tile);
            else conv_matrix(P.in[22], 1024, 1024, Wout, 0, t - 4672, tile);
        }
        for (int idx = cblk * 512 + TIDX; idx < 8 * 256 * 256; idx += G * 512) {
            const int n = idx >> 16, row = (idx >> 8) & 255, kk = idx & 255, bj = row >> 7, d = row & 127;
            float v = 0.f; if ((kk >> 7) == (n & 1)) v = (bj ? P.in[17] : P.in[15])[(size_t)n * 16384 + (kk & 127) * 128 + d];
            Wbd[idx] = f2b(v);
        }
        if (PROBE == 12 || PROBE == 13) { unsigned char* dst = (PROBE == 12) ? (ws + WS_R2) : ((unsigned char*)P.out + SLOT);
            for (int rep = 0; rep < 4; ++rep) for (size_t i = ((size_t)cblk * 512 + TIDX) * 16; i < SLOT; i += (size_t)G * 512 * 16) *(u32x4*)(dst + i) = (u32x4){(unsigned)rep, 0u, 0u, 0u}; }
        if (cblk == 0) { for (int c = TIDX; c < 1024; c += 512) { LBv[c] = 1.f / (1.f + __expf(P.in[11][1024 + c] - P.in[11][c])); LCv[c] = -8.f * log1pf(__expf(-P.in[19][c])); } }
        norm_rows<false>(P.in[0], P.in[1], P.in[5], HN);
    }
    GSYNC_CG(); STOPCHK(0);
    { DEF_PTRS SchedSimple S{HN.p, HN.s, Wgu, DM, DM, 22, G, cblk, 0}; EpiGU E{ACT}; gemm_phase(lds, DM, DM, S, E); if (PROBE == 1) gemm_phase(lds, DM, DM, S, E); sk_gu(HN.s, Wgu, ACT.s, (float*)shm); if (PROBE == 9) sk_gu(HN.s, Wgu, ACT.s, (float*)shm); }
    GSYNC(); STOPCHK(1);
    { DEF_PTRS SchedSimple S{ACT.p, ACT.s, Wd, DFF, DFF, 4, G, cblk, 0}; EpiResT<false> E{P.in[0], X1, 0.5f}; gemm_phase(lds, DFF, DFF, S, E); sk_res<11, false>(ACT.s, Wd, P.in[1], X1 + (size_t)TP * DM, 0.5f, (float*)shm); }
    GSYNC(); STOPCHK(2);
    {
        DEF_PTRS
        float* tile = (float*)shm;
        for (int t = cblk; t < 2112; t += G) {
            if (t < 704) conv_matrix(P.in[24], 1024, 2816, Wgu, 1, t, tile);
            else if (t < 1408) conv_matrix(P.in[25], 1024, 2816, Wgu, 2, t - 704, tile);
            else conv_matrix(P.in[26], 2816, 1024, Wd, 0, t - 1408, tile);
        }
        norm_rows<true>(X1, X1 + (size_t)TP * DM, P.in[9], HN);
    }
    GSYNC(); STOPCHK(3);
    { DEF_PTRS SchedSimple S{HN.p, HN.s, Win, DM, DM, 16, G, cblk, 0}; EpiInA E{QS, LF, VV, GS, LBv}; gemm_phase(lds, DM, DM, S, E); if (PROBE == 11) gemm_phase(lds, DM, DM, S, E); sk_ina(HN.s, Win, QS.s, LF.s, VV.s, GS.s, LBv, (float*)shm); if (PROBE == 9) sk_ina(HN.s, Win, QS.s, LF.s, VV.s, GS.s, LBv, (float*)shm); }
    GSYNC(); STOPCHK(4);
    hgrn_h1(P, shm); if (PROBE == 3) hgrn_h1(P, shm);
    GSYNC(); STOPCHK(5);
    hgrn_h2(P);
    if (PROBE == 21) { GSYNC(); GSYNC(); GSYNC(); GSYNC(); }
    if (PROBE == 8) { GSYNC(); hgrn_h1(P, shm); GSYNC(); hgrn_h2(P); }
    GSYNC(); STOPCHK(6);
    if (PROBE == 18) hgrn_h3(P, shm, (u16*)(P.out + O_YP) + (size_t)TP * DM);
    hgrn_h3(P, shm, (u16*)(P.out + O_YP));
    GSYNC(); STOPCHK(7);
    { DEF_PTRS SchedSimple S{HN.p, HN.s, Win + (size_t)4096 * DM, DM, DM, 8, G, cblk, 0}; EpiInB E{XR, YG}; gemm_phase(lds, DM, DM, S, E); if (PROBE == 14) gemm_phase(lds, DM, DM, S, E); if (PROBE == 27 || PROBE == 28 || PROBE == 29) { SchedLim SL{HN.p, HN.s, Win + (size_t)4096 * DM, DM, DM, 8, G, cblk, PROBE == 27 ? 1 : (PROBE == 28 ? 2 : 4)}; EpiNull EN{(float*)(ws + WS_AGG)}; gemm_phase(lds, DM, DM, SL, EN); }
        if (PROBE == 25 || PROBE == 26) { SchedLim SL{HN.p, HN.s, Win + (size_t)4096 * DM, DM, DM, 8, G, cblk, PROBE == 25 ? 1 : 2}; EpiInBP EP{(u16*)(P.out + O_HS), 1024}; gemm_phase(lds, DM, DM, SL, EP); } if (PROBE == 23) { EpiInBP EP{(u16*)(P.out + O_HS), 1088}; gemm_phase(lds, DM, DM, S, EP); } if (PROBE == 24) { EpiInBP EP{(u16*)(P.out + O_HS), 1024}; gemm_phase(lds, DM, DM, S, EP); } if (PROBE == 15) { EpiNull EN{(float*)(ws + WS_AGG)}; gemm_phase(lds, DM, DM, S, EN); } sk_inb(HN.s, Win, XR.s, YG.s, (float*)shm); if (PROBE == 9) sk_inb(HN.s, Win, XR.s, YG.s, (float*)shm); }
    GSYNC(); STOPCHK(8);
    conv_phase(P); if (PROBE == 4) conv_phase(P); if (PROBE == 20) hgrn_sample(P, shm, (u16*)(P.ws + WS_SIDE + 10 * SSLOT)); hgrn_sample(P, shm, (u16*)(P.ws + WS_SIDE + 4 * SSLOT));
    GSYNC(); STOPCHK(9);
    { DEF_PTRS SchedSimple S{XC.p, XC.s, Wbd, DM, 256, 8, G, cblk, 256}; EpiBD E{XC, XR, P.in[16], P.in[18], LCv}; gemm_phase(lds, 256, DM, S, E); sk_bd(XC.s, Wbd, P.in[16], P.in[18], LCv, TA.s, XR.s); }
    GSYNC(); STOPCHK(10);
    lru_pass1(P); if (PROBE == 5) lru_pass1(P);
    GSYNC(); STOPCHK(11);
    if (PROBE == 19) lru_pass2(P, (unsigned*)((u16*)(P.out + O_YP) + (size_t)TP * DM), true);
    lru_pass2(P, (unsigned*)(P.ws + WS_R1), false);
    GSYNC(); STOPCHK(12);
    { DEF_PTRS SchedMerge S{HN, GS, YG, Win, Waup, Wbup, G, cblk}; EpiMerge E{GT, TA, MB}; gemm_phase(lds, DM, DM, S, E); if (PROBE == 10) gemm_phase(lds, DM, DM, S, E); sk_merge(HN.s, GS.s, YG.s, Win, Waup, Wbup, MB.s, (float*)shm); if (PROBE == 9) sk_merge(HN.s, GS.s, YG.s, Win, Waup, Wbup, MB.s, (float*)shm); }
    GSYNC(); STOPCHK(13);
    { DEF_PTRS SchedSimple S{MB.p, MB.s, Wout, DM, DM, 4, G, cblk, 0}; EpiResT<true> E{X1, X1, 1.0f}; gemm_phase(lds, DM, DM, S, E); sk_res<4, true>(MB.s, Wout, X1 + (size_t)TP * DM, X1 + (size_t)TP * DM, 1.0f, (float*)shm); }
    GSYNC(); STOPCHK(14);
    { DEF_PTRS norm_rows<true>(X1, X1 + (size_t)TP * DM, P.in[23], HN); }
    GSYNC(); STOPCHK(15);
    { DEF_PTRS SchedSimple S{HN.p, HN.s, Wgu, DM, DM, 22, G, cblk, 0}; EpiGU E{ACT}; gemm_phase(lds, DM, DM, S, E); sk_gu(HN.s, Wgu, ACT.s, (float*)shm); if (PROBE == 9) sk_gu(HN.s, Wgu, ACT.s, (float*)shm); }
    GSYNC(); STOPCHK(16);
    { DEF_PTRS SchedSimple S{ACT.p, ACT.s, Wd, DFF, DFF, 4, G, cblk, 0}; EpiResT<true> E{X1, X1, 0.5f}; gemm_phase(lds, DFF, DFF, S, E); sk_res<11, true>(ACT.s, Wd, X1 + (size_t)TP * DM, X1 + (size_t)TP * DM, 0.5f, (float*)shm); }
    GSYNC(); STOPCHK(17);
    { DEF_PTRS final_norm(X1, P.in[27], P.out + O_YP, P.out + O_YS); }
}

extern "C" void kernel_launch(void* const* d_in, const int* in_sizes, int n_in, void* d_out, int out_size, void* d_ws, size_t ws_size, hipStream_t stream) {
    static int grid = 0;
    if (grid == 0) {
        int dev = 0, cus = 0, per_cu = 0;
        if (n_in != 28 || ws_size < WS_END) { fprintf(stderr, "kernel_launch: unexpected n_in %d / ws_size %zu (need %zu)\n", n_in, ws_size, (size_t)WS_END); grid = -1; return; }
        (void)hipGetDevice(&dev); (void)hipDeviceGetAttribute(&cus, hipDeviceAttributeMultiprocessorCount, dev);
        if (hipFuncSetAttribute((const void*)mega, hipFuncAttributeMaxDynamicSharedMemorySize, LDS_BYTES) != hipSuccess) { fprintf(stderr, "kernel_launch: hipFuncSetAttribute failed\n"); grid = -1; return; }
        if (hipOccupancyMaxActiveBlocksPerMultiprocessor(&per_cu, (const void*)mega, 512, LDS_BYTES) != hipSuccess || per_cu < 1) { fprintf(stderr, "kernel_launch: occupancy query gave %d\n", per_cu); per_cu = 1; (void)hipGetLastError(); }
        grid = cus * 1;
    }
    if (grid < 0) return;
    const float* ins[28]; for (int i = 0; i < 28; ++i) ins[i] = (const float*)d_in[i];
    float* outp = (float*)d_out; unsigned char* wsp = (unsigned char*)d_ws;
    if (hipMemsetAsync((char*)d_ws + WS_BAR, 0, 16384, stream) != hipSuccess) { fprintf(stderr, "kernel_launch: memset failed\n"); return; }
    void* args[30]; for (int i = 0; i < 28; ++i) args[i] = (void*)&ins[i];
    args[28] = (void*)&outp; args[29] = (void*)&wsp;
    hipError_t e = hipLaunchCooperativeKernel((void*)mega, dim3(grid), dim3(512), args, LDS_BYTES, stream);
    if (e != hipSuccess) fprintf(stderr, "cooperative launch failed: %s (grid %d)\n", hipGetErrorString(e), grid);
}
```

Before: 1.589 ms.

## Prefetch next HGRN chunk into registers and restructure sample-path split-K GEMMs

The HGRN chunk phases (h1, h3) now issue global loads for the next work item's log-forget, value, query and state tiles into registers right after the current item's LDS commit, so the loads overlap with compute. Query values are staged through LDS instead of strided global reads. The small-batch sample-path GEMMs are rewritten so each work item loads its A fragment once and reuses it across several output column groups with one reduction barrier, rather than a reduce-and-sync per 16-column slice. Register pressure rises from the prefetch buffers, and several helper paths (barrier made noinline, weight-conversion loop flattened) change code size.

```diff
diff --git a/kernel.hip b/kernel.hip
--- a/kernel.hip
+++ b/kernel.hip
@@ -452,26 +452,32 @@
 constexpr int L_BL = 0, L_TOT = 32768, L_RED = 34816, L_QE = 35328, L_KE = 52736, L_VT = 70144, L_AM = 88576, L_ST = 97792;
 constexpr int QS_ = 136, VS_ = 72;
 
-__device__ __forceinline__ void load_lf_chunk(const u16* lfp, int row0, int h, float* bL, const float* lbv) {
+struct Pre2 { u32x4 a, b; };
+__device__ __forceinline__ Pre2 issue_rowseg(const u16* base, int row0, int h) {
+    const int tid = TIDX, r = tid >> 3, seg = tid & 7;
+    const u16* p = base + (size_t)(row0 + r) * DM + h * 128 + seg * 16;
+    Pre2 o; o.a = *(const u32x4*)p; o.b = *(const u32x4*)(p + 8); return o;
+}
+__device__ __forceinline__ void commit_lf(const Pre2& pr, int h, float* bL, const float* lbv) {
     const int tid = TIDX, r = tid >> 3, seg = tid & 7;
     float lb[16];
 #pragma unroll
     for (int i = 0; i < 4; ++i) { const f32x4 t = *(const f32x4*)(lbv + h * 128 + seg * 16 + 4 * i); lb[4 * i] = t.x; lb[4 * i + 1] = t.y; lb[4 * i + 2] = t.z; lb[4 * i + 3] = t.w; }
-    const u16* p = lfp + (size_t)(row0 + r) * DM + h * 128 + seg * 16;
-    const u32x4 w0 = *(const u32x4*)p, w1 = *(const u32x4*)(p + 8);
     float* d = bL + r * 128 + seg * 16;
-    const unsigned ws[8] = {w0.x, w0.y, w0.z, w0.w, w1.x, w1.y, w1.z, w1.w};
+    const unsigned ws[8] = {pr.a.x, pr.a.y, pr.a.z, pr.a.w, pr.b.x, pr.b.y, pr.b.z, pr.b.w};
 #pragma unroll
     for (int i = 0; i < 8; ++i) { const float p0 = h2f((u16)(ws[i] & 0xffffu)), p1 = h2f((u16)(ws[i] >> 16));
         d[2 * i] = __logf(lb[2 * i] + (1.f - lb[2 * i]) * sigm(p0)); d[2 * i + 1] = __logf(lb[2 * i + 1] + (1.f - lb[2 * i + 1]) * sigm(p1)); }
 }
-__device__ __forceinline__ void load_vT(const u16* vp, int row0, int h, u16* vT) {
-    const int tid = TIDX, s = tid >> 3, seg = tid & 7;
-    const u16* p = vp + (size_t)(row0 + s) * DM + h * 128 + seg * 16;
-    const u32x4 w0 = *(const u32x4*)p, w1 = *(const u32x4*)(p + 8);
-    const unsigned ws[8] = {w0.x, w0.y, w0.z, w0.w, w1.x, w1.y, w1.z, w1.w};
-#pragma unroll
-    for (int i = 0; i < 8; ++i) { vT[(seg * 16 + 2 * i) * VS_ + s] = (u16)(ws[i] & 0xffffu); vT[(seg * 16 + 2 * i + 1) * VS_ + s] = (u16)(ws[i] >> 16); }
+__device__ __forceinline__ void commit_vT(const Pre2& pr, u16* vT) {
+    const int tid = TIDX, sI = tid >> 3, seg = tid & 7;
+    const unsigned ws[8] = {pr.a.x, pr.a.y, pr.a.z, pr.a.w, pr.b.x, pr.b.y, pr.b.z, pr.b.w};
+#pragma unroll
+    for (int i = 0; i < 8; ++i) { vT[(seg * 16 + 2 * i) * VS_ + sI] = (u16)(ws[i] & 0xffffu); vT[(seg * 16 + 2 * i + 1) * VS_ + sI] = (u16)(ws[i] >> 16); }
+}
+__device__ __forceinline__ void commit_rows(const Pre2& pr, u16* dst  ) {
+    const int tid = TIDX, r = tid >> 3, seg = tid & 7;
+    *(u32x4*)(dst + r * QS_ + seg * 16) = pr.a; *(u32x4*)(dst + r * QS_ + seg * 16 + 8) = pr.b;
 }
 
 __device__ __forceinline__ void hgrn_h1(const Params& P, unsigned char* sm) {
@@ -479,11 +485,14 @@
     const u16* lfp = (const u16*)(P.ws + WS_R1); const u16* vp = (const u16*)(P.ws + WS_R2);
     u16* Sb = (u16*)(P.out + O_HS); float* BLg = (float*)(P.ws + WS_BL);
     const int tid = TIDX, lane = tid & 63, w = tid >> 6, fr = lane & 15, fq = lane >> 4;
+    Pre2 plf, pv;
+    { const int it0 = blockIdx.x; if (it0 < 2048) { const int h0 = it0 & 7, c0 = (it0 >> 3) & 31, b0 = it0 >> 8; plf = issue_rowseg(lfp, b0 * SEQ + c0 * 64, h0); pv = issue_rowseg(vp, b0 * SEQ + c0 * 64, h0); } }
     for (int item = blockIdx.x; item < 2048; item += gridDim.x) {
         const int h = item & 7, c = (item >> 3) & 31, b = item >> 8; const int row0 = b * SEQ + c * 64;
         const int sidx = (b * 8 + h) * 32 + c;
-        load_lf_chunk(lfp, row0, h, bL, (const float*)(P.ws + WS_LB)); load_vT(vp, row0, h, vT);
-        __syncthreads();
+        commit_lf(plf, h, bL, (const float*)(P.ws + WS_LB)); commit_vT(pv, vT);
+        __syncthreads();
+        { const int nit = item + (int)gridDim.x; if (nit < 2048) { const int nh = nit & 7, nc = (nit >> 3) & 31, nb = nit >> 8; const int nrow0 = nb * SEQ + nc * 64; plf = issue_rowseg(lfp, nrow0, nh); pv = issue_rowseg(vp, nrow0, nh); } }
         const int col = tid & 127, part = tid >> 7; float lf[16]; float run = 0.f;
 #pragma unroll
         for (int i = 0; i < 16; ++i) { lf[i] = bL[(part * 16 + i) * 128 + col]; run += lf[i]; }
@@ -540,14 +549,24 @@
     u16* gsp = (u16*)(P.out + O_YP);
     const u16* Sb = (const u16*)(P.out + O_HS); const float* onorm = P.in[12];
     const int tid = TIDX, lane = tid & 63, w = tid >> 6, fr = lane & 15, fq = lane >> 4;
+    Pre2 plf, pv, pq; u32x4 pS[4];
+    { const int it0 = blockIdx.x; if (it0 < 2048) { const int h0 = it0 & 7, c0 = (it0 >> 3) & 31, b0 = it0 >> 8; const int r00 = b0 * SEQ + c0 * 64;
+        plf = issue_rowseg(lfp, r00, h0); pv = issue_rowseg(vp, r00, h0); pq = issue_rowseg(qsp, r00, h0);
+        const u16* sp = Sb + (size_t)((b0 * 8 + h0) * 32 + c0) * 16384;
+#pragma unroll
+        for (int p = 0; p < 4; ++p) { const int idx = tid + 512 * p, dv = idx >> 4, k8 = (idx & 15) * 8; pS[p] = *(const u32x4*)(sp + dv * 128 + k8); } } }
     for (int item = blockIdx.x; item < 2048; item += gridDim.x) {
         const int h = item & 7, c = (item >> 3) & 31, b = item >> 8; const int row0 = b * SEQ + c * 64;
-        const int sidx = (b * 8 + h) * 32 + c;
-        load_lf_chunk(lfp, row0, h, bL, (const float*)(P.ws + WS_LB)); load_vT(vp, row0, h, vT);
-        { const u16* sp = Sb + (size_t)sidx * 16384;
-#pragma unroll
-          for (int p = 0; p < 4; ++p) { const int idx = tid + 512 * p, dv = idx >> 4, k8 = (idx & 15) * 8; *(u32x4*)(ST + dv * QS_ + k8) = *(const u32x4*)(sp + dv * 128 + k8); } }
-        __syncthreads();
+        const int sidx = (b * 8 + h) * 32 + c; (void)sidx;
+        commit_lf(plf, h, bL, (const float*)(P.ws + WS_LB)); commit_vT(pv, vT); commit_rows(pq, qe);
+#pragma unroll
+        for (int p = 0; p < 4; ++p) { const int idx = tid + 512 * p, dv = idx >> 4, k8 = (idx & 15) * 8; *(u32x4*)(ST + dv * QS_ + k8) = pS[p]; }
+        __syncthreads();
+        { const int nit = item + (int)gridDim.x; if (nit < 2048) { const int nh = nit & 7, nc = (nit >> 3) & 31, nb = nit >> 8; const int nrow0 = nb * SEQ + nc * 64;
+            plf = issue_rowseg(lfp, nrow0, nh); pv = issue_rowseg(vp, nrow0, nh); pq = issue_rowseg(qsp, nrow0, nh);
+            const u16* sp = Sb + (size_t)((nb * 8 + nh) * 32 + nc) * 16384;
+#pragma unroll
+            for (int p = 0; p < 4; ++p) { const int idx = tid + 512 * p, dv = idx >> 4, k8 = (idx & 15) * 8; pS[p] = *(const u32x4*)(sp + dv * 128 + k8); } } }
         const int col = tid & 127, part = tid >> 7; float lf[16]; float run = 0.f;
 #pragma unroll
         for (int i = 0; i < 16; ++i) { lf[i] = bL[(part * 16 + i) * 128 + col]; run += lf[i]; }
@@ -556,9 +575,9 @@
         float off = 0.f;
 #pragma unroll
         for (int p = 0; p < 4; ++p) { const float t = tot[p * 128 + col]; if (p < part) off += t; }
-        float bc = off; const u16* qp = qsp + (size_t)(row0 + part * 16) * DM + h * 128 + col;
-#pragma unroll
-        for (int i = 0; i < 16; ++i) { bc += lf[i]; const float q = silu(b2f(qp[(size_t)i * DM]));
+        float bc = off;
+#pragma unroll
+        for (int i = 0; i < 16; ++i) { bc += lf[i]; const float q = silu(b2f(qe[(part * 16 + i) * QS_ + col]));
             qe[(part * 16 + i) * QS_ + col] = f2b(q * __expf(bc)); ke[(part * 16 + i) * QS_ + col] = f2b((1.f - __expf(lf[i])) * __expf(-bc)); }
         __syncthreads();
         {
@@ -711,75 +730,106 @@
     for (int k0 = 0; k0 < 128; k0 += 32) { const bf16x8 a = *(const bf16x8*)(Ap + k0), b = *(const bf16x8*)(Bp + k0); acc = __builtin_amdgcn_mfma_f32_16x16x32_bf16(b, a, acc, 0, 0, 0); }
     return acc;
 }
-template <int KS, int RT, int CH>
-__device__ __forceinline__ f32x4 sk_ks(const u16* A  , int lda, const u16* Brow, float* red, int w, int fr, int fq, int lane) {
-    __builtin_amdgcn_sched_barrier(0);
-    const int kb = w * KS * 32 + 8 * fq;
-    f32x4 acc[RT];
-#pragma unroll
-    for (int mt = 0; mt < RT; ++mt) acc[mt] = (f32x4){0.f, 0.f, 0.f, 0.f};
-    const u16* ap = A + (size_t)fr * lda + kb; const u16* bp = Brow + kb;
-#pragma unroll
-    for (int c0 = 0; c0 < KS; c0 += CH) {
-        bf16x8 bfr[CH], afr[CH][RT];
-#pragma unroll
-        for (int s = 0; s < CH; ++s) if (c0 + s < KS) {
-            bfr[s] = *(const bf16x8*)(bp + (c0 + s) * 32);
-#pragma unroll
-            for (int mt = 0; mt < RT; ++mt) afr[s][mt] = *(const bf16x8*)(ap + (size_t)(16 * mt) * lda + (c0 + s) * 32);
-        }
-#pragma unroll
-        for (int s = 0; s < CH; ++s) if (c0 + s < KS) {
-#pragma unroll
-            for (int mt = 0; mt < RT; ++mt) acc[mt] = __builtin_amdgcn_mfma_f32_16x16x32_bf16(bfr[s], afr[s][mt], acc[mt], 0, 0, 0);
-        }
-        asm volatile("" ::: "memory");
-    }
-#pragma unroll
-    for (int mt = 0; mt < RT; ++mt) *(f32x4*)(red + (size_t)((w * RT + mt) * 64 + lane) * 4) = acc[mt];
-    __syncthreads();
+template <int KS> __device__ __forceinline__ void sk_loadA(bf16x8 (&afr)[KS], const u16* Arow0, int lda, int w, int fr, int fq) {
+    const u16* ap = Arow0 + (size_t)fr * lda + w * KS * 32 + 8 * fq;
+#pragma unroll
+    for (int s = 0; s < KS; ++s) afr[s] = *(const bf16x8*)(ap + s * 32);
+}
+#define SK3_SETUP const int tid = TIDX, lane = tid & 63, w = tid >> 6, fr = lane & 15, fq = lane >> 4;
+#define SK3_ITEMS for (int it = (int)blockIdx.x; it < 256; it += (int)gridDim.x)
+#define SK3_RED(v, NV) (red + (size_t)(((w) * (NV) + (v)) * 64 + lane) * 4)
+#define SK3_GET(ww, v, NV) (*(const f32x4*)(red + (size_t)(((ww) * (NV) + (v)) * 64 + lane) * 4))
+template <int KS, int NV, class BP>
+__device__ __forceinline__ void sk_parts(const bf16x8 (&afr)[KS], const BP& Bp, float* red, int w, int fq, int lane) {
+    bf16x8 b[NV][KS];
+#pragma unroll
+    for (int v = 0; v < NV; ++v) { const u16* bp = Bp(v);
+        if (bp) {
+#pragma unroll
+            for (int s = 0; s < KS; ++s) b[v][s] = *(const bf16x8*)(bp + w * KS * 32 + 8 * fq + s * 32);
+        } else {
+#pragma unroll
+            for (int s = 0; s < KS; ++s) b[v][s] = (bf16x8){0, 0, 0, 0, 0, 0, 0, 0};
+        } }
+#pragma unroll
+    for (int v = 0; v < NV; ++v) { f32x4 acc = (f32x4){0.f, 0.f, 0.f, 0.f};
+#pragma unroll
+        for (int s = 0; s < KS; ++s) acc = __builtin_amdgcn_mfma_f32_16x16x32_bf16(b[v][s], afr[s], acc, 0, 0, 0);
+        *(f32x4*)SK3_RED(v, NV) = acc; }
+}
+__device__ __forceinline__ f32x4 sk_sum(const float* red, int v, int NV, int lane) {
     f32x4 r = (f32x4){0.f, 0.f, 0.f, 0.f};
-    if (w < RT) {
-#pragma unroll
-        for (int ww = 0; ww < 8; ++ww) r += *(const f32x4*)(red + (size_t)((ww * RT + w) * 64 + lane) * 4);
-    }
-    __syncthreads();
-    __builtin_amdgcn_sched_barrier(0);
+#pragma unroll
+    for (int ww = 0; ww < 8; ++ww) r += *(const f32x4*)(red + (size_t)((ww * NV + v) * 64 + lane) * 4);
     return r;
+}
+__device__ __forceinline__ void sk_gu(const u16* hn_s, const u16* Wgu, u16* act_s, float* red) {
+    SK3_SETUP
+    SK3_ITEMS { const int rt = it & 7, cr = it >> 3, r = rt * 16 + fr;
+        bf16x8 afr[4]; sk_loadA<4>(afr, hn_s + (size_t)(rt * 16) * DM, DM, w, fr, fq);
+        for (int bt = 0; bt < 2; ++bt) {
+            auto Bp = [&](int v) -> const u16* { const int sl = cr + 32 * (4 * bt + (v >> 1)); if (sl >= 176) return nullptr; const int f0 = sl * 16, br = (f0 >> 7) * 256 + (f0 & 127) + (v & 1) * 128; return Wgu + (size_t)(br + fr) * DM; };
+            sk_parts<4, 8>(afr, Bp, red, w, fq, lane);
+            __syncthreads();
+            if (w < 4) { const int sl = cr + 32 * (4 * bt + w); if (sl < 176) { const f32x4 g = sk_sum(red, 2 * w, 8, lane), u = sk_sum(red, 2 * w + 1, 8, lane);
+                *(u32x2*)(act_s + (size_t)r * DFF + sl * 16 + 4 * fq) = pk4(silu4(g) * u); } }
+            __syncthreads();
+        } }
+}
+template <int KS, bool R16>
+__device__ __forceinline__ void sk_res(const u16* a_s, const u16* Bt, const void* resid, u16* out, float scale, float* red) {
+    SK3_SETUP
+    SK3_ITEMS { const int rt = it & 7, cr = it >> 3, r = rt * 16 + fr;
+        bf16x8 afr[KS]; sk_loadA<KS>(afr, a_s + (size_t)(rt * 16) * (256 * KS), 256 * KS, w, fr, fq);
+        auto Bp = [&](int v) -> const u16* { return Bt + (size_t)((cr * 2 + v) * 16 + fr) * (256 * KS); };
+        sk_parts<KS, 2>(afr, Bp, red, w, fq, lane);
+        __syncthreads();
+        if (w < 2) { const f32x4 a = sk_sum(red, w, 2, lane); const size_t off = (size_t)r * DM + (cr * 2 + w) * 16 + 4 * fq;
+            const f32x4 rv = R16 ? up4(*(const u32x2*)((const u16*)resid + off)) : *(const f32x4*)((const float*)resid + off);
+            *(u32x2*)(out + off) = pk4(rv + scale * a); }
+        __syncthreads(); }
+}
+__device__ __forceinline__ void sk_ina(const u16* hn_s, const u16* Win, u16* qs, u16* lf, u16* vv, u16* gs, const float* lbv, float* red) {
+    SK3_SETUP
+    SK3_ITEMS { const int rt = it & 7, cr = it >> 3, r = rt * 16 + fr;
+        bf16x8 afr[4]; sk_loadA<4>(afr, hn_s + (size_t)(rt * 16) * DM, DM, w, fr, fq);
+        auto Bp = [&](int v) -> const u16* { return Win + (size_t)((cr * 8 + v) * 16 + fr) * DM; };
+        sk_parts<4, 8>(afr, Bp, red, w, fq, lane);
+        __syncthreads();
+        { const f32x4 a = sk_sum(red, w, 8, lane); const int n0 = (cr * 8 + w) * 16, seg = n0 >> 10, c = (n0 & 1023) + 4 * fq;
+          if (seg == 1) { u32x2 o; o.x = pkh(a.x, a.y); o.y = pkh(a.z, a.w); *(u32x2*)(lf + (size_t)r * DM + c) = o; }
+          else { u16* d = seg == 0 ? qs : (seg == 2 ? vv : gs); *(u32x2*)(d + (size_t)r * DM + c) = pk4(a); } }
+        __syncthreads(); }
+}
+__device__ __forceinline__ void sk_inb(const u16* hn_s, const u16* Win, u16* xr, u16* yg, float* red) {
+    SK3_SETUP
+    SK3_ITEMS { const int rt = it & 7, cr = it >> 3, r = rt * 16 + fr;
+        bf16x8 afr[4]; sk_loadA<4>(afr, hn_s + (size_t)(rt * 16) * DM, DM, w, fr, fq);
+        auto Bp = [&](int v) -> const u16* { return Win + (size_t)(4096 + (cr * 4 + v) * 16 + fr) * DM; };
+        sk_parts<4, 4>(afr, Bp, red, w, fq, lane);
+        __syncthreads();
+        if (w < 4) { const f32x4 a = sk_sum(red, w, 4, lane); const int n0 = (cr * 4 + w) * 16, seg = n0 >> 10, c = (n0 & 1023) + 4 * fq;
+            *(u32x2*)((seg == 0 ? xr : yg) + (size_t)r * DM + c) = pk4(a); }
+        __syncthreads(); }
+}
+__device__ __forceinline__ void sk_merge(const u16* hn_s, const u16* oa_s, const u16* ob_s, const u16* Win, const u16* Waup, const u16* Wbup, u16* mb_s, float* red) {
+    SK3_SETUP
+    SK3_ITEMS { const int rt = it & 7, cr = it >> 3, r = rt * 16 + fr;
+        bf16x8 ah[4], aa[4], ab[4];
+        sk_loadA<4>(ah, hn_s + (size_t)(rt * 16) * DM, DM, w, fr, fq); sk_loadA<4>(aa, oa_s + (size_t)(rt * 16) * DM, DM, w, fr, fq); sk_loadA<4>(ab, ob_s + (size_t)(rt * 16) * DM, DM, w, fr, fq);
+        auto Bg = [&](int v) -> const u16* { return Win + (size_t)((v < 2 ? 6144 : 7168) + (cr * 2 + (v & 1)) * 16 + fr) * DM; };
+        auto Ba = [&](int v) -> const u16* { return Waup + (size_t)((cr * 2 + v) * 16 + fr) * DM; };
+        auto Bb = [&](int v) -> const u16* { return Wbup + (size_t)((cr * 2 + v) * 16 + fr) * DM; };
+        sk_parts<4, 4>(ah, Bg, red, w, fq, lane);
+        sk_parts<4, 2>(aa, Ba, red + 4 * 8 * 256, w, fq, lane);
+        sk_parts<4, 2>(ab, Bb, red + 6 * 8 * 256, w, fq, lane);
+        __syncthreads();
+        if (w < 2) { const f32x4 g1 = sk_sum(red, w, 4, lane), g2 = sk_sum(red, 2 + w, 4, lane), a = sk_sum(red + 4 * 8 * 256, w, 2, lane), b = sk_sum(red + 6 * 8 * 256, w, 2, lane);
+            *(u32x2*)(mb_s + (size_t)r * DM + (cr * 2 + w) * 16 + 4 * fq) = pk4(sig4(g1) * a + sig4(g2) * b); }
+        __syncthreads(); }
 }
 #define SK_SETUP const int tid = TIDX, lane = tid & 63, w = tid >> 6, fr = lane & 15, fq = lane >> 4;
 #define SK_LOOP(ni) for (int it = (int)gridDim.x - 1 - (int)blockIdx.x; it < (ni); it += (int)gridDim.x)
-__device__ __forceinline__ void sk_gu(const u16* hn_s, const u16* Wgu, u16* act_s, float* red) {
-    SK_SETUP
-    SK_LOOP(176) { const int f0 = it * 16, br = (f0 >> 7) * 256 + (f0 & 127), r = 16 * w + fr;
-        const f32x4 g = sk_ks<4, 8, 4>(hn_s, DM, Wgu + (size_t)(br + fr) * DM, red, w, fr, fq, lane);
-        const f32x4 u = sk_ks<4, 8, 4>(hn_s, DM, Wgu + (size_t)(br + 128 + fr) * DM, red, w, fr, fq, lane);
-        *(u32x2*)(act_s + (size_t)r * DFF + f0 + 4 * fq) = pk4(silu4(g) * u); }
-}
-template <int KS, bool R16>
-__device__ __forceinline__ void sk_res(const u16* a_s, const u16* Bt, const void* resid, u16* out, float scale, float* red) {
-    SK_SETUP
-    SK_LOOP(256) { const int n0 = (it >> 2) * 16, rg = it & 3, r = rg * 32 + 16 * w + fr;
-        const f32x4 a = sk_ks<KS, 2, KS>(a_s + (size_t)(rg * 32) * (256 * KS), 256 * KS, Bt + (size_t)(n0 + fr) * (256 * KS), red, w, fr, fq, lane);
-        if (w < 2) { const size_t off = (size_t)r * DM + n0 + 4 * fq;
-            const f32x4 rv = R16 ? up4(*(const u32x2*)((const u16*)resid + off)) : *(const f32x4*)((const float*)resid + off);
-            *(u32x2*)(out + off) = pk4(rv + scale * a); } }
-}
-__device__ __forceinline__ void sk_ina(const u16* hn_s, const u16* Win, u16* qs, u16* lf, u16* vv, u16* gs, const float* lbv, float* red) {
-    SK_SETUP
-    SK_LOOP(256) { const int n0 = it * 16, seg = n0 >> 10, c = (n0 & 1023) + 4 * fq, r = 16 * w + fr;
-        const f32x4 a = sk_ks<4, 8, 4>(hn_s, DM, Win + (size_t)(n0 + fr) * DM, red, w, fr, fq, lane);
-        if (seg == 0) *(u32x2*)(qs + (size_t)r * DM + c) = pk4(a);
-        else if (seg == 1) { u32x2 o; o.x = pkh(a.x, a.y); o.y = pkh(a.z, a.w); *(u32x2*)(lf + (size_t)r * DM + c) = o; }
-        else if (seg == 2) *(u32x2*)(vv + (size_t)r * DM + c) = pk4(a);
-        else *(u32x2*)(gs + (size_t)r * DM + c) = pk4(a); }
-}
-__device__ __forceinline__ void sk_inb(const u16* hn_s, const u16* Win, u16* xr, u16* yg, float* red) {
-    SK_SETUP
-    SK_LOOP(256) { const int n0 = (it >> 1) * 16, rg = it & 1, seg = n0 >> 10, c = (n0 & 1023) + 4 * fq, r = rg * 64 + 16 * w + fr;
-        const f32x4 a = sk_ks<4, 4, 4>(hn_s + (size_t)(rg * 64) * DM, DM, Win + (size_t)(4096 + n0 + fr) * DM, red, w, fr, fq, lane);
-        if (w < 4) { if (seg == 0) *(u32x2*)(xr + (size_t)r * DM + c) = pk4(a); else *(u32x2*)(yg + (size_t)r * DM + c) = pk4(a); } }
-}
 __device__ __forceinline__ void sk_bd(const u16* xc_s, const u16* Wbd, const float* ba, const float* bx, const float* lc, u16* la_s, u16* bt_s) {
     SK_SETUP
     SK_LOOP(64) { const int ch0 = it * 16, n = ch0 >> 7, d0 = ch0 & 127, c = ch0 + 4 * fq, r = 16 * w + fr;
@@ -789,13 +839,6 @@
         const f32x4 rr = sig4(pa + *(const f32x4*)(ba + c)), ig = sig4(px + *(const f32x4*)(bx + c)); const f32x4 la = rr * *(const f32x4*)(lc + c);
         const f32x4 xv = up4(*(const u32x2*)(xc_s + (size_t)r * DM + c));
         *(u32x2*)(la_s + (size_t)r * DM + c) = pk4(la); *(u32x2*)(bt_s + (size_t)r * DM + c) = pk4(sqrt4(nexpm1_4(2.f * la)) * ig * xv); }
-}
-__device__ __forceinline__ void sk_merge(const u16* hn_s, const u16* oa_s, const u16* ob_s, const u16* Win, const u16* Waup, const u16* Wbup, u16* mb_s, float* red) {
-    SK_SETUP
-    SK_LOOP(256) { const int n0 = (it >> 2) * 16, rg = it & 3, r = rg * 32 + 16 * w + fr; const size_t bo = (size_t)(n0 + fr) * DM, ao = (size_t)(rg * 32) * DM;
-        const f32x4 g1 = sk_ks<4, 2, 4>(hn_s + ao, DM, Win + (size_t)6144 * DM + bo, red, w, fr, fq, lane), a = sk_ks<4, 2, 4>(oa_s + ao, DM, Waup + bo, red, w, fr, fq, lane);
-        const f32x4 g2 = sk_ks<4, 2, 4>(hn_s + ao, DM, Win + (size_t)7168 * DM + bo, red, w, fr, fq, lane), b = sk_ks<4, 2, 4>(ob_s + ao, DM, Wbup + bo, red, w, fr, fq, lane);
-        if (w < 2) *(u32x2*)(mb_s + (size_t)r * DM + n0 + 4 * fq) = pk4(sig4(g1) * a + sig4(g2) * b); }
 }
 
 #define XB_TMO      128
@@ -830,7 +873,7 @@
     }
     nloc = mine > 0u ? mine : 1u; nx = cnt > 0u ? cnt : 1u;
 }
-__device__ __forceinline__ void xcd_barrier(const XcdBarrier& b) {
+__device__ __noinline__ void xcd_barrier(const XcdBarrier b) {
     asm volatile("s_waitcnt vmcnt(0)" ::: "memory");
     __syncthreads();
     if (threadIdx.x == 0) {
@@ -907,15 +950,17 @@
     {
         DEF_PTRS
         float* tile = (float*)shm;
-        for (int rep = 0; rep < (PROBE == 7 ? 2 : 1); ++rep)
+#pragma unroll 1
         for (int t = cblk; t < 4928; t += G) {
-            if (t < 704) conv_matrix(P.in[6], 1024, 2816, Wgu, 1, t, tile);
-            else if (t < 1408) conv_matrix(P.in[7], 1024, 2816, Wgu, 2, t - 704, tile);
-            else if (t < 2112) conv_matrix(P.in[8], 2816, 1024, Wd, 0, t - 1408, tile);
-            else if (t < 4160) conv_matrix(P.in[10], 1024, 8192, Win, 0, t - 2112, tile);
-            else if (t < 4416) conv_matrix(P.in[20], 1024, 1024, Waup, 0, t - 4160, tile);
-            else if (t < 4672) conv_matrix(P.in[21], 1024, 1024, Wbup, 0, t - 4416, tile);
-            else conv_matrix(P.in[22], 1024, 1024, Wout, 0, t - 4672, tile);
+            const float* src; u16* dst; int K, N, mode, tt;
+            if (t < 704) { src = P.in[6]; dst = Wgu; K = 1024; N = 2816; mode = 1; tt = t; }
+            else if (t < 1408) { src = P.in[7]; dst = Wgu; K = 1024; N = 2816; mode = 2; tt = t - 704; }
+            else if (t < 2112) { src = P.in[8]; dst = Wd; K = 2816; N = 1024; mode = 0; tt = t - 1408; }
+            else if (t < 4160) { src = P.in[10]; dst = Win; K = 1024; N = 8192; mode = 0; tt = t - 2112; }
+            else if (t < 4416) { src = P.in[20]; dst = Waup; K = 1024; N = 1024; mode = 0; tt = t - 4160; }
+            else if (t < 4672) { src = P.in[21]; dst = Wbup; K = 1024; N = 1024; mode = 0; tt = t - 4416; }
+            else { src = P.in[22]; dst = Wout; K = 1024; N = 1024; mode = 0; tt = t - 4672; }
+            conv_matrix(src, K, N, dst, mode, tt, tile);
         }
         for (int idx = cblk * 512 + TIDX; idx < 8 * 256 * 256; idx += G * 512) {
             const int n = idx >> 16, row = (idx >> 8) & 255, kk = idx & 255, bj = row >> 7, d = row & 127;
@@ -935,10 +980,13 @@
     {
         DEF_PTRS
         float* tile = (float*)shm;
+#pragma unroll 1
         for (int t = cblk; t < 2112; t += G) {
-            if (t < 704) conv_matrix(P.in[24], 1024, 2816, Wgu, 1, t, tile);
-            else if (t < 1408) conv_matrix(P.in[25], 1024, 2816, Wgu, 2, t - 704, tile);
-            else conv_matrix(P.in[26], 2816, 1024, Wd, 0, t - 1408, tile);
+            const float* src; u16* dst; int K, N, mode, tt;
+            if (t < 704) { src = P.in[24]; dst = Wgu; K = 1024; N = 2816; mode = 1; tt = t; }
+            else if (t < 1408) { src = P.in[25]; dst = Wgu; K = 1024; N = 2816; mode = 2; tt = t - 704; }
+            else { src = P.in[26]; dst = Wd; K = 2816; N = 1024; mode = 0; tt = t - 1408; }
+            conv_matrix(src, K, N, dst, mode, tt, tile);
         }
         norm_rows<true>(X1, X1 + (size_t)TP * DM, P.in[9], HN);
     }
@@ -955,7 +1003,9 @@
     hgrn_h3(P, shm, (u16*)(P.out + O_YP));
     GSYNC(); STOPCHK(7);
     { DEF_PTRS SchedSimple S{HN.p, HN.s, Win + (size_t)4096 * DM, DM, DM, 8, G, cblk, 0}; EpiInB E{XR, YG}; gemm_phase(lds, DM, DM, S, E); if (PROBE == 14) gemm_phase(lds, DM, DM, S, E); if (PROBE == 27 || PROBE == 28 || PROBE == 29) { SchedLim SL{HN.p, HN.s, Win + (size_t)4096 * DM, DM, DM, 8, G, cblk, PROBE == 27 ? 1 : (PROBE == 28 ? 2 : 4)}; EpiNull EN{(float*)(ws + WS_AGG)}; gemm_phase(lds, DM, DM, SL, EN); }
-        if (PROBE == 25 || PROBE == 26) { SchedLim SL{HN.p, HN.s, Win + (size_t)4096 * DM, DM, DM, 8, G, cblk, PROBE == 25 ? 1 : 2}; EpiInBP EP{(u16*)(P.out + O_HS), 1024}; gemm_phase(lds, DM, DM, SL, EP); } if (PROBE == 23) { EpiInBP EP{(u16*)(P.out + O_HS), 1088}; gemm_phase(lds, DM, DM, S, EP); } if (PROBE == 24) { EpiInBP EP{(u16*)(P.out + O_HS), 1024}; gemm_phase(lds, DM, DM, S, EP); } if (PROBE == 15) { EpiNull EN{(float*)(ws + WS_AGG)}; gemm_phase(lds, DM, DM, S, EN); } sk_inb(HN.s, Win, XR.s, YG.s, (float*)shm); if (PROBE == 9) sk_inb(HN.s, Win, XR.s, YG.s, (float*)shm); }
+        if (PROBE == 25 || PROBE == 26) { SchedLim SL{HN.p, HN.s, Win + (size_t)4096 * DM, DM, DM, 8, G, cblk, PROBE == 25 ? 1 : 2}; EpiInBP EP{(u16*)(P.out + O_HS), 1024}; gemm_phase(lds, DM, DM, SL, EP); } if (PROBE == 23) { EpiInBP EP{(u16*)(P.out + O_HS), 1088}; gemm_phase(lds, DM, DM, S, EP); } if (PROBE == 24) { EpiInBP EP{(u16*)(P.out + O_HS), 1024}; gemm_phase(lds, DM, DM, S, EP); } if (PROBE == 15) { EpiNull EN{(float*)(ws + WS_AGG)}; gemm_phase(lds, DM, DM, S, EN); } { const int nrep = (PROBE == 30) ? 9 : 1;
+#pragma unroll 1
+          for (int rep = 0; rep < nrep; ++rep) sk_inb(HN.s, Win, XR.s, YG.s, (float*)shm); } if (PROBE == 9) sk_inb(HN.s, Win, XR.s, YG.s, (float*)shm); }
     GSYNC(); STOPCHK(8);
     conv_phase(P); if (PROBE == 4) conv_phase(P); if (PROBE == 20) hgrn_sample(P, shm, (u16*)(P.ws + WS_SIDE + 10 * SSLOT)); hgrn_sample(P, shm, (u16*)(P.ws + WS_SIDE + 4 * SSLOT));
     GSYNC(); STOPCHK(9);
```

Result: faster. 1.546 ms (-2.7%).
